# Kernel tuning notes

Measured on AMD Instinct MI355X. Metric: run time of the kernel, lower is better.

## Reference

```python
"""Hybrid streaming-encoder trunk: DEPTH post-norm (DeepNorm) layers, each a single
mixer sub-layer with two parallel token-mixer branches merged by per-channel
sigmoid gates (Griffin/Hawk-style merge):
  branch A: gated linear attention (GLA) with low-rank data-dependent decay,
            computed chunkwise (chunk-causal: bidirectional decay inside a
            64-frame chunk, recurrent state across chunks)
  branch B: multi-scale trailing-window pooling mixer (PoolFormer style)
Each branch is widened Mamba-style with a SiLU gate path from the shared input
projection.
Inputs : x (BATCH, SEQ, D_MODEL) float32 plus per-layer stacked weights.
Output : (BATCH, SEQ, D_MODEL).
"""
import jax, jax.numpy as jnp
from jax import lax
import numpy as np

D_MODEL = 1024
BATCH = 4
SEQ = 8192
DEPTH = 4

CHUNK = 64
GLA_HEADS = 4
GLA_DK = D_MODEL // 2
GLA_DV = D_MODEL
GLA_HEAD_DK = GLA_DK // GLA_HEADS
GLA_HEAD_DV = GLA_DV // GLA_HEADS
GATE_RANK = 16
GATE_TAU = 16.0
POOL_WIDTH = D_MODEL
POOL_WINDOWS = (2, 4, 8, 16)
POOL_GROUPS = len(POOL_WINDOWS)
POOL_GROUP_DIM = POOL_WIDTH // POOL_GROUPS
N_BRANCHES = 2
IN_SPLITS = (GLA_DK, GLA_DK, GLA_DV, GLA_DV, GATE_RANK, POOL_WIDTH, POOL_WIDTH, N_BRANCHES * D_MODEL)
IN_COLS = sum(IN_SPLITS)
IN_OFFSETS = tuple(int(v) for v in np.cumsum(IN_SPLITS)[:-1])
DEEPNORM_ALPHA = (2.0 * DEPTH) ** 0.25
DEEPNORM_BETA = (8.0 * DEPTH) ** -0.25
EPS = 1e-5


def _layernorm(x, g, b):
    x32 = x.astype(jnp.float32)
    mu = jnp.mean(x32, axis=-1, keepdims=True)
    var = jnp.mean(jnp.square(x32 - mu), axis=-1, keepdims=True)
    return ((x32 - mu) * lax.rsqrt(var + EPS) * g + b).astype(x.dtype)


def _gla_chunked(q, k, v, log_alpha):
    """q,k,log_alpha: (B,S,H,dk); v: (B,S,H,dv). Returns (B,S,H,dv) float32.
    Inter-chunk: S_c = diag(prod alpha) S_{c-1} + sum_s (k_s * decay_to_end) v_s^T.
    Intra-chunk (chunk-causal): weight q_t.(k_s * exp(-|G_t - G_s|)) for all t,s in chunk."""
    B, S, H, dk = q.shape
    dv = v.shape[-1]
    nc = S // CHUNK

    def to_chunks(a):
        return a.reshape(B, nc, CHUNK, H, a.shape[-1]).transpose(1, 0, 3, 2, 4)

    qc, kc, vc, lac = to_chunks(q), to_chunks(k), to_chunks(v), to_chunks(log_alpha)

    def step(state, inp):
        qb, kb, vb, lab = inp
        G = jnp.cumsum(lab, axis=2)
        decay = jnp.exp(-jnp.abs(G[:, :, :, None, :] - G[:, :, None, :, :]))
        scores = jnp.einsum('bhtd,bhsd,bhtsd->bhts', qb, kb, decay)
        o_intra = jnp.einsum('bhts,bhsv->bhtv', scores, vb)
        o_inter = jnp.einsum('bhtd,bhdv->bhtv', qb * jnp.exp(G), state)
        G_last = G[:, :, -1:, :]
        new_state = jnp.exp(G_last)[:, :, 0, :, None] * state + jnp.einsum(
            'bhsd,bhsv->bhdv', kb * jnp.exp(G_last - G), vb)
        return new_state, o_intra + o_inter

    state0 = jnp.zeros((B, H, dk, dv), jnp.float32)
    _, o = lax.scan(step, state0, (qc, kc, vc, lac))
    return o.transpose(1, 0, 3, 2, 4).reshape(B, S, H, dv)


def _multiscale_pool(u, w_grp, scale):
    """u: (B,S,POOL_WIDTH). Group g: trailing mean over POOL_WINDOWS[g] frames
    (cumulative-sum form, mean over available frames) minus the frame itself,
    then per-group linear map and per-channel scale."""
    B, S, _ = u.shape
    ug = u.astype(jnp.float32).reshape(B, S, POOL_GROUPS, POOL_GROUP_DIM)
    csum = jnp.cumsum(ug, axis=1)
    pos = jnp.arange(1, S + 1)
    means = []
    for g, w in enumerate(POOL_WINDOWS):
        c = csum[:, :, g]
        shifted = jnp.pad(c, ((0, 0), (w, 0), (0, 0)))[:, :S]
        cnt = jnp.minimum(pos, w).astype(jnp.float32)
        means.append((c - shifted) / cnt[None, :, None])
    pooled = jnp.stack(means, axis=2) - ug
    mixed = jnp.einsum('bsgi,gio->bsgo', pooled, w_grp)
    return mixed.reshape(B, S, POOL_WIDTH) * scale


def _layer(x, w_in, w_alpha_up, b_alpha, gla_norm_g, w_pool_grp, pool_scale,
           b_merge, w_proj_a, w_proj_b, w_out, ln_g, ln_b):
    B, S, _ = x.shape
    h = x @ w_in
    q, k, v, gate_a, alpha_low, pool_in, gate_b, merge_logits = jnp.split(h, IN_OFFSETS, axis=-1)

    log_alpha = jax.nn.log_sigmoid((alpha_low @ w_alpha_up + b_alpha).astype(jnp.float32)) / GATE_TAU
    qh = q.reshape(B, S, GLA_HEADS, GLA_HEAD_DK) * (GLA_HEAD_DK ** -0.5)
    kh = k.reshape(B, S, GLA_HEADS, GLA_HEAD_DK)
    vh = v.reshape(B, S, GLA_HEADS, GLA_HEAD_DV)
    lah = log_alpha.reshape(B, S, GLA_HEADS, GLA_HEAD_DK)
    o = _gla_chunked(qh, kh, vh, lah)
    o = o * lax.rsqrt(jnp.mean(jnp.square(o), axis=-1, keepdims=True) + EPS) * gla_norm_g
    y_a = o.reshape(B, S, GLA_DV).astype(x.dtype) * jax.nn.silu(gate_a)

    y_b = _multiscale_pool(pool_in, w_pool_grp, pool_scale).astype(x.dtype) * jax.nn.silu(gate_b)

    gates = jax.nn.sigmoid(merge_logits + b_merge)
    g_a, g_b = jnp.split(gates, N_BRANCHES, axis=-1)
    merged = g_a * (y_a @ w_proj_a) + g_b * (y_b @ w_proj_b)
    y = merged @ w_out

    return _layernorm(DEEPNORM_ALPHA * x + y, ln_g, ln_b)


def setup_inputs(seed: int = 0) -> dict:
    key = jax.random.key(seed)
    ks = jax.random.split(key, 14)
    f32 = jnp.float32
    nrm = lambda k, shape, s: jax.random.normal(k, shape, f32) * s
    return {
        "x": jax.random.normal(ks[0], (BATCH, SEQ, D_MODEL), f32),
        "w_in": nrm(ks[1], (DEPTH, D_MODEL, IN_COLS), D_MODEL ** -0.5),
        "w_alpha_up": nrm(ks[2], (DEPTH, GATE_RANK, GLA_DK), GATE_RANK ** -0.5),
        "b_alpha": nrm(ks[3], (DEPTH, GLA_DK), 0.01),
        "gla_norm_g": 1.0 + nrm(ks[4], (DEPTH, GLA_HEADS, GLA_HEAD_DV), 0.02),
        "w_pool_grp": nrm(ks[5], (DEPTH, POOL_GROUPS, POOL_GROUP_DIM, POOL_GROUP_DIM), POOL_GROUP_DIM ** -0.5),
        "pool_scale": 1.0 + nrm(ks[6], (DEPTH, POOL_WIDTH), 0.02),
        "b_merge": nrm(ks[7], (DEPTH, N_BRANCHES * D_MODEL), 0.01),
        "w_proj_a": nrm(ks[8], (DEPTH, GLA_DV, D_MODEL), DEEPNORM_BETA * GLA_DV ** -0.5),
        "w_proj_b": nrm(ks[9], (DEPTH, POOL_WIDTH, D_MODEL), DEEPNORM_BETA * POOL_WIDTH ** -0.5),
        "w_out": nrm(ks[10], (DEPTH, D_MODEL, D_MODEL), DEEPNORM_BETA * D_MODEL ** -0.5),
        "ln_g": 1.0 + nrm(ks[11], (DEPTH, D_MODEL), 0.02),
        "ln_b": nrm(ks[12], (DEPTH, D_MODEL), 0.01),
    }


def reference(x, w_in, w_alpha_up, b_alpha, gla_norm_g, w_pool_grp, pool_scale,
              b_merge, w_proj_a, w_proj_b, w_out, ln_g, ln_b):
    for l in range(DEPTH):
        x = _layer(x, w_in[l], w_alpha_up[l], b_alpha[l], gla_norm_g[l], w_pool_grp[l],
                   pool_scale[l], b_merge[l], w_proj_a[l], w_proj_b[l], w_out[l],
                   ln_g[l], ln_b[l])
    return x
```

## Files before the change

kernel.hip:

```cpp
#include <hip/hip_runtime.h>
#include <hip/hip_cooperative_groups.h>
#include <cstdio>
#include <cstdint>
namespace cg = cooperative_groups;

#ifndef N_LAUNCH_MODE
#define N_LAUNCH_MODE 0
#endif

#ifndef DUP_SP
#define DUP_SP -1
#endif
#ifndef SYNC_REPS
#define SYNC_REPS 1
#endif
#define LAS __attribute__((address_space(3)))
typedef unsigned short bf16_t;
typedef short bf16x8 __attribute__((ext_vector_type(8)));
typedef float f32x4 __attribute__((ext_vector_type(4)));
typedef float f32x2 __attribute__((ext_vector_type(2)));
typedef unsigned u32x4 __attribute__((ext_vector_type(4)));
typedef unsigned u32x2 __attribute__((ext_vector_type(2)));

constexpr int MTOK = 32768, DM = 1024, SEQ = 8192, DEPTH = 4, INC = 7184;
constexpr int NCH = 128;
constexpr float LN_EPS = 1e-5f;
constexpr float DN_ALPHA = 1.6817928305074290f;
constexpr float QSCALE = 0.08838834764831845f;
constexpr size_t UNITB = (size_t)MTOK * 1024 * 2;
constexpr size_t WS_X = 0, WS_QK = 1 * UNITB, WS_V = 2 * UNITB, WS_GA = 3 * UNITB, WS_GB = 4 * UNITB, WS_PIN = 5 * UNITB, WS_F1 = 6 * UNITB, WS_F2 = 7 * UNITB;
constexpr size_t WS_MG = WS_QK;
constexpr size_t WS_US = WS_PIN;
constexpr size_t WS_W1A = WS_F2;
constexpr size_t WS_WM = WS_W1A + (size_t)5120 * 1024 * 2;
constexpr size_t WS_WA = WS_WM + (size_t)2048 * 1024 * 2;
constexpr size_t WS_WB = WS_WA + (size_t)1024 * 1024 * 2;
constexpr size_t WS_WO = WS_WB + (size_t)1024 * 1024 * 2;
constexpr size_t WS_WG = WS_WO + (size_t)1024 * 1024 * 2;
constexpr size_t WS_AL = WS_WG + (size_t)4 * 256 * 256 * 2;
constexpr size_t WS_DF = WS_AL + (size_t)MTOK * 16 * 4;
constexpr size_t WS_BAR = WS_DF + (size_t)2048 * 128 * 4;
constexpr size_t BAR_BYTES = 16384;
constexpr size_t WS_END = WS_BAR + BAR_BYTES;
constexpr int LDS_PHASE = 131072, LDS_BYTES = LDS_PHASE + 64;

#define GAS __attribute__((address_space(1)))
template <class T> __device__ __forceinline__ T gld(const void* p) { return *(const GAS T*)p; }
template <class T> __device__ __forceinline__ void gst(void* p, const T v) { *(GAS T*)p = v; }
__device__ __forceinline__ unsigned cvt_pk_bf16(float lo, float hi) { unsigned r; asm volatile("v_cvt_pk_bf16_f32 %0, %1, %2" : "=v"(r) : "v"(lo), "v"(hi)); return r; }
__device__ __forceinline__ float bf_lo(unsigned w) { return __uint_as_float(w << 16); }
__device__ __forceinline__ float bf_hi(unsigned w) { return __uint_as_float(w & 0xffff0000u); }
__device__ __forceinline__ float bf2f(bf16_t b) { return __uint_as_float((unsigned)b << 16); }
__device__ __forceinline__ float sigmoidf_(float z) { return 1.0f / (1.0f + __expf(-z)); }
__device__ __forceinline__ float siluf_(float z) { return z / (1.0f + __expf(-z)); }

namespace pg8 {
constexpr int BM = 256, BK = 64, HALF = 128, HTB = HALF * BK * 2, STAGE_BYTES = 8 * HTB, NXCD = 8, WGM = 8;
__host__ __device__ __forceinline__ int lds_byte(int r, int c) { const int st = (r >> 4) * 2 + (c >> 5), rr = r & 15, cc = c & 31, ob = rr * 64 + cc * 2; return st * 1024 + (ob ^ (((ob >> 9) & 1) << 5)); }
__host__ __device__ __forceinline__ void stage_rc(int b, int& R, int& C) { const int st = b / 1024, sb = b % 1024, swz = sb ^ (((sb >> 9) & 1) << 5); R = (st >> 1) * 16 + swz / 64; C = (st & 1) * 32 + (swz % 64) / 2; }
__host__ __device__ __forceinline__ int perm32(int rho) { const int n = rho >> 4, i = rho & 15; return 8 * (i >> 2) + 4 * n + (i & 3); }

struct Unit { const char* A; const char* B; int pm, pn, kind, keep; };
struct Gemm { int lda, ldb, K; };

struct Sched {
    const char *A0, *A1, *B0, *B1; size_t a_pm, a_pn, b_pn; int nM, nN, nwg, G, c, chain;
    __device__ __forceinline__ bool next(int i, Unit& u) const {
        const int ti = (chain == 2) ? (i >> 1) : i, which = (chain == 2) ? (i & 1) : 0;
        const long L = (long)ti * G + c; if (L >= nwg) return false;
        int wgid = (int)L; { const int q = nwg / NXCD, r = nwg % NXCD, xcd = wgid % NXCD, off = wgid / NXCD; wgid = (xcd < r ? xcd * (q + 1) : r * (q + 1) + (xcd - r) * q) + off; }
        const int nig = WGM * nN, gid = wgid / nig, fm = gid * WGM, gsz = (nM - fm) < WGM ? (nM - fm) : WGM;
        u.pm = fm + ((wgid % nig) % gsz); u.pn = (wgid % nig) / gsz;
        u.A = (which ? A1 : A0) + (size_t)u.pm * a_pm + (size_t)u.pn * a_pn; u.B = (which ? B1 : B0) + (size_t)u.pn * b_pn;
        u.kind = which; u.keep = (chain == 2 && which == 0) ? 1 : 0; return true;
    }
};

template <class Epi>
__device__ __forceinline__ void gemm_phase(LAS unsigned char* lds, const int tid, const Gemm g, const Sched& S, const Epi& E) {
    const int wid = __builtin_amdgcn_readfirstlane(tid >> 6), lane = tid & 63, wr = wid >> 2, wc = wid & 3, fr = lane & 15, fq = lane >> 4;
    const int K = g.K, nt = K / BK;
    unsigned voffA[2], voffB[2];
#pragma unroll
    for (int i = 0; i < 2; ++i) { int R, C; stage_rc(tid * 16 + i * 8192, R, C); const int Rb = Epi::PERM ? ((R & ~31) + perm32(R & 31)) : R;
        voffA[i] = (unsigned)(R * g.lda + C) * 2u; voffB[i] = (unsigned)(Rb * g.ldb + C) * 2u; }
    const size_t kstep = (size_t)(BK * 2);
    const size_t hstepA = (size_t)HALF * g.lda * 2, hstepB = (size_t)HALF * g.ldb * 2;
    const unsigned ldsw = (unsigned)wid * 1024u;
    const int aoff = lds_byte(wr * 64 + fr, fq * 8), boff = lds_byte(wc * 32 + fr, fq * 8);
#define PG8_SA(b, h) (((b) * 2 + (h)) * HTB)
#define PG8_SB(b, h) ((4 + (b) * 2 + (h)) * HTB)
#define PG8_STAGE(bufoff, gbase, voff) do { _Pragma("unroll") for (int _i = 0; _i < 2; ++_i) \
        __builtin_amdgcn_global_load_lds((const unsigned*)((const char*)(gbase) + (voff)[_i]), (LAS unsigned*)(lds + (bufoff) + ldsw + _i * 8192), 16, 0, 0); } while (0)
#define PG8_LDA(dst, b, h) do { _Pragma("unroll") for (int m = 0; m < 4; ++m) _Pragma("unroll") for (int k = 0; k < 2; ++k) dst[m][k] = *(const LAS bf16x8*)(lds + PG8_SA(b, h) + aoff + m * 2048 + k * 1024); } while (0)
#define PG8_LDB(dst, b, h) do { _Pragma("unroll") for (int n = 0; n < 2; ++n) _Pragma("unroll") for (int k = 0; k < 2; ++k) dst[n][k] = *(const LAS bf16x8*)(lds + PG8_SB(b, h) + boff + n * 2048 + k * 1024); } while (0)
#define PG8_MMA(ai, bj, At, Bt) do { __builtin_amdgcn_s_setprio(1); _Pragma("unroll") for (int m = 0; m < 4; ++m) _Pragma("unroll") for (int n = 0; n < 2; ++n) _Pragma("unroll") for (int k = 0; k < 2; ++k) \
        acc[ai][bj][m][n] = __builtin_amdgcn_mfma_f32_16x16x32_bf16(Bt[n][k], At[m][k], acc[ai][bj][m][n], 0, 0, 0); __builtin_amdgcn_s_setprio(0); } while (0)
#define PG8_WAIT_V(n) asm volatile("s_waitcnt vmcnt(" #n ")" ::: "memory")
#define PG8_WAIT_L(n) asm volatile("s_waitcnt lgkmcnt(" #n ")" ::: "memory")
#define PG8_BAR __builtin_amdgcn_s_barrier()
#define PG8_SCHED __builtin_amdgcn_sched_barrier(0)
    Unit cur, nxt; int ui = 0;
    if (!S.next(0, cur)) return;
    f32x4 acc[2][2][4][2];
#pragma unroll
    for (int a = 0; a < 2; ++a)
#pragma unroll
        for (int b = 0; b < 2; ++b)
#pragma unroll
            for (int m = 0; m < 4; ++m)
#pragma unroll
                for (int n = 0; n < 2; ++n) acc[a][b][m][n] = (f32x4){0.f, 0.f, 0.f, 0.f};
    bf16x8 At[4][2], B0[2][2], B1[2][2];
    const char* cA = cur.A; const char* cB = cur.B;
    PG8_STAGE(PG8_SB(0, 0), cB, voffB); PG8_STAGE(PG8_SB(0, 1), cB + hstepB, voffB); PG8_STAGE(PG8_SA(0, 0), cA, voffA); PG8_STAGE(PG8_SA(0, 1), cA + hstepA, voffA);
    if (wr == 1) PG8_BAR;
    PG8_WAIT_V(2); PG8_BAR;
    PG8_STAGE(PG8_SB(1, 0), cB + kstep, voffB); PG8_STAGE(PG8_SA(1, 0), cA + kstep, voffA); PG8_STAGE(PG8_SB(1, 1), cB + hstepB + kstep, voffB);
    PG8_WAIT_V(6); PG8_BAR;
    for (;;) {
        const bool has_next = S.next(ui + 1, nxt);
        const char* nA = has_next ? nxt.A : cA; const char* nB = has_next ? nxt.B : cB;
        for (int t = 0; t < nt; t += 2) {
            const bool last = (t == nt - 2);
            const char* a1 = cA + (size_t)(t + 1) * kstep;
            const char* a2 = last ? nA : cA + (size_t)(t + 2) * kstep; const char* b2 = last ? nB : cB + (size_t)(t + 2) * kstep;
            const char* a3 = a2 + kstep; const char* b3 = b2 + kstep;
            PG8_LDB(B0, 0, 0); PG8_LDB(B1, 0, 1); PG8_SCHED; PG8_LDA(At, 0, 0); PG8_STAGE(PG8_SA(1, 1), a1 + hstepA, voffA);
            PG8_WAIT_V(8); PG8_WAIT_L(0); PG8_BAR; PG8_MMA(0, 0, At, B0); PG8_MMA(0, 1, At, B1); PG8_BAR; PG8_SCHED;
            PG8_LDA(At, 0, 1); PG8_STAGE(PG8_SB(0, 0), b2, voffB); PG8_STAGE(PG8_SB(0, 1), b2 + hstepB, voffB); PG8_STAGE(PG8_SA(0, 0), a2, voffA);
            PG8_WAIT_V(8); PG8_WAIT_L(0); PG8_BAR; PG8_MMA(1, 0, At, B0); PG8_MMA(1, 1, At, B1); PG8_BAR; PG8_SCHED;
            PG8_LDB(B0, 1, 0); PG8_LDB(B1, 1, 1); PG8_SCHED; PG8_LDA(At, 1, 0); PG8_STAGE(PG8_SA(0, 1), a2 + hstepA, voffA);
            PG8_WAIT_V(8); PG8_WAIT_L(0); PG8_BAR; PG8_MMA(0, 0, At, B0); PG8_MMA(0, 1, At, B1); PG8_BAR; PG8_SCHED;
            PG8_LDA(At, 1, 1); PG8_STAGE(PG8_SB(1, 0), b3, voffB); PG8_STAGE(PG8_SB(1, 1), b3 + hstepB, voffB); PG8_STAGE(PG8_SA(1, 0), a3, voffA);
            PG8_WAIT_V(8); PG8_WAIT_L(0); PG8_BAR; PG8_MMA(1, 0, At, B0); PG8_MMA(1, 1, At, B1); PG8_BAR; PG8_SCHED;
        }
        if (wr == 0) PG8_BAR;
        { int t2 = tid; asm volatile("" : "+v"(t2));
          const int l2 = t2 & 63; E(acc, cur, wr, wc, l2 & 15, l2 >> 4); }
        if (!has_next) break;
        if (!cur.keep) {
#pragma unroll
            for (int a = 0; a < 2; ++a)
#pragma unroll
                for (int b = 0; b < 2; ++b)
#pragma unroll
                    for (int m = 0; m < 4; ++m)
#pragma unroll
                        for (int n = 0; n < 2; ++n) acc[a][b][m][n] = (f32x4){0.f, 0.f, 0.f, 0.f};
        }
        cur = nxt; cA = nA; cB = nB; ++ui;
        if (wr == 1) PG8_BAR;
    }
    PG8_WAIT_V(0);
    PG8_BAR;
#undef PG8_SA
#undef PG8_SB
#undef PG8_STAGE
#undef PG8_LDA
#undef PG8_LDB
#undef PG8_MMA
#undef PG8_WAIT_V
#undef PG8_WAIT_L
#undef PG8_BAR
#undef PG8_SCHED
}

struct EpiSplit {
    static constexpr bool PERM = true;
    bf16_t* base;
    __device__ __forceinline__ void operator()(const f32x4 (&acc)[2][2][4][2], const Unit& u, int wr, int wc, int fr, int fq) const {
        const int row0 = u.pm * BM + wr * 64 + fr; const int colt = u.pn * BM; const int t = colt >> 10;
        bf16_t* b = base + (size_t)t * ((size_t)MTOK * 1024); const int col0 = (colt & 1023) + wc * 32 + 8 * fq;
#pragma unroll
        for (int ai = 0; ai < 2; ++ai)
#pragma unroll
            for (int m = 0; m < 4; ++m) { bf16_t* rowp = b + (size_t)(row0 + ai * HALF + m * 16) * 1024 + col0;
#pragma unroll
                for (int bj = 0; bj < 2; ++bj) { const f32x4 v0 = acc[ai][bj][m][0], v1 = acc[ai][bj][m][1];
                    u32x4 w; w.x = cvt_pk_bf16(v0[0], v0[1]); w.y = cvt_pk_bf16(v0[2], v0[3]); w.z = cvt_pk_bf16(v1[0], v1[1]); w.w = cvt_pk_bf16(v1[2], v1[3]);
                    gst<u32x4>(rowp + bj * HALF, w); } }
    }
};
struct EpiSig {
    static constexpr bool PERM = true;
    bf16_t* O; const float* bias;
    __device__ __forceinline__ void operator()(const f32x4 (&acc)[2][2][4][2], const Unit& u, int wr, int wc, int fr, int fq) const {
        const int row0 = u.pm * BM + wr * 64 + fr; const int col0 = u.pn * BM + wc * 32 + 8 * fq;
        f32x4 bv[2][2];
#pragma unroll
        for (int bj = 0; bj < 2; ++bj)
#pragma unroll
            for (int n = 0; n < 2; ++n) bv[bj][n] = gld<f32x4>(bias + col0 + bj * HALF + 4 * n);
#pragma unroll
        for (int ai = 0; ai < 2; ++ai)
#pragma unroll
            for (int m = 0; m < 4; ++m) { bf16_t* rowp = O + (size_t)(row0 + ai * HALF + m * 16) * 2048 + col0;
#pragma unroll
                for (int bj = 0; bj < 2; ++bj) { f32x4 v0 = acc[ai][bj][m][0] + bv[bj][0], v1 = acc[ai][bj][m][1] + bv[bj][1];
#pragma unroll
                    for (int j = 0; j < 4; ++j) { v0[j] = sigmoidf_(v0[j]); v1[j] = sigmoidf_(v1[j]); }
                    u32x4 w; w.x = cvt_pk_bf16(v0[0], v0[1]); w.y = cvt_pk_bf16(v0[2], v0[3]); w.z = cvt_pk_bf16(v1[0], v1[1]); w.w = cvt_pk_bf16(v1[2], v1[3]);
                    gst<u32x4>(rowp + bj * HALF, w); } }
    }
};
struct EpiPool {
    static constexpr bool PERM = true;
    bf16_t* GB; const float* scale;
    __device__ __forceinline__ void operator()(const f32x4 (&acc)[2][2][4][2], const Unit& u, int wr, int wc, int fr, int fq) const {
        const int row0 = u.pm * BM + wr * 64 + fr; const int col0 = u.pn * BM + wc * 32 + 8 * fq;
        f32x4 sv[2][2];
#pragma unroll
        for (int bj = 0; bj < 2; ++bj)
#pragma unroll
            for (int n = 0; n < 2; ++n) sv[bj][n] = gld<f32x4>(scale + col0 + bj * HALF + 4 * n);
#pragma unroll
        for (int ai = 0; ai < 2; ++ai)
#pragma unroll
            for (int m = 0; m < 4; ++m) { bf16_t* rowp = GB + (size_t)(row0 + ai * HALF + m * 16) * 1024 + col0;
#pragma unroll
                for (int bj = 0; bj < 2; ++bj) { const u32x4 gw = gld<u32x4>(rowp + bj * HALF);
                    f32x4 v0 = acc[ai][bj][m][0] * sv[bj][0], v1 = acc[ai][bj][m][1] * sv[bj][1];
                    v0[0] *= siluf_(bf_lo(gw.x)); v0[1] *= siluf_(bf_hi(gw.x)); v0[2] *= siluf_(bf_lo(gw.y)); v0[3] *= siluf_(bf_hi(gw.y));
                    v1[0] *= siluf_(bf_lo(gw.z)); v1[1] *= siluf_(bf_hi(gw.z)); v1[2] *= siluf_(bf_lo(gw.w)); v1[3] *= siluf_(bf_hi(gw.w));
                    u32x4 w; w.x = cvt_pk_bf16(v0[0], v0[1]); w.y = cvt_pk_bf16(v0[2], v0[3]); w.z = cvt_pk_bf16(v1[0], v1[1]); w.w = cvt_pk_bf16(v1[2], v1[3]);
                    gst<u32x4>(rowp + bj * HALF, w); } }
    }
};
struct EpiProj {
    static constexpr bool PERM = true;
    const bf16_t* MG; bf16_t* O;
    __device__ __forceinline__ void operator()(f32x4 (&acc)[2][2][4][2], const Unit& u, int wr, int wc, int fr, int fq) const {
        const int row0 = u.pm * BM + wr * 64 + fr; const int col0 = u.pn * BM + wc * 32 + 8 * fq;
        if (u.kind == 0) {
#pragma unroll
            for (int ai = 0; ai < 2; ++ai)
#pragma unroll
                for (int m = 0; m < 4; ++m) { const bf16_t* gp = MG + (size_t)(row0 + ai * HALF + m * 16) * 2048 + col0;
#pragma unroll
                    for (int bj = 0; bj < 2; ++bj) { const u32x4 ga = gld<u32x4>(gp + bj * HALF), gb = gld<u32x4>(gp + 1024 + bj * HALF);
                        f32x4& v0 = acc[ai][bj][m][0]; f32x4& v1 = acc[ai][bj][m][1];
                        v0[0] *= bf_lo(ga.x) * __builtin_amdgcn_rcpf(bf_lo(gb.x)); v0[1] *= bf_hi(ga.x) * __builtin_amdgcn_rcpf(bf_hi(gb.x));
                        v0[2] *= bf_lo(ga.y) * __builtin_amdgcn_rcpf(bf_lo(gb.y)); v0[3] *= bf_hi(ga.y) * __builtin_amdgcn_rcpf(bf_hi(gb.y));
                        v1[0] *= bf_lo(ga.z) * __builtin_amdgcn_rcpf(bf_lo(gb.z)); v1[1] *= bf_hi(ga.z) * __builtin_amdgcn_rcpf(bf_hi(gb.z));
                        v1[2] *= bf_lo(ga.w) * __builtin_amdgcn_rcpf(bf_lo(gb.w)); v1[3] *= bf_hi(ga.w) * __builtin_amdgcn_rcpf(bf_hi(gb.w)); } }
        } else {
#pragma unroll
            for (int ai = 0; ai < 2; ++ai)
#pragma unroll
                for (int m = 0; m < 4; ++m) { const size_t r = (size_t)(row0 + ai * HALF + m * 16); const bf16_t* gp = MG + r * 2048 + 1024 + col0; bf16_t* rowp = O + r * 1024 + col0;
#pragma unroll
                    for (int bj = 0; bj < 2; ++bj) { const u32x4 gb = gld<u32x4>(gp + bj * HALF);
                        const f32x4 v0 = acc[ai][bj][m][0], v1 = acc[ai][bj][m][1];
                        u32x4 w; w.x = cvt_pk_bf16(v0[0] * bf_lo(gb.x), v0[1] * bf_hi(gb.x)); w.y = cvt_pk_bf16(v0[2] * bf_lo(gb.y), v0[3] * bf_hi(gb.y));
                        w.z = cvt_pk_bf16(v1[0] * bf_lo(gb.z), v1[1] * bf_hi(gb.z)); w.w = cvt_pk_bf16(v1[2] * bf_lo(gb.w), v1[3] * bf_hi(gb.w));
                        gst<u32x4>(rowp + bj * HALF, w); } }
        }
    }
};
struct EpiOut {
    static constexpr bool PERM = false;
    const float* xres; float* out;
    __device__ __forceinline__ void operator()(const f32x4 (&acc)[2][2][4][2], const Unit& u, int wr, int wc, int fr, int fq) const {
        const int row0 = u.pm * BM + wr * 64 + fr, col0 = u.pn * BM + wc * 32 + 4 * fq;
#pragma unroll
        for (int ai = 0; ai < 2; ++ai)
#pragma unroll
            for (int m = 0; m < 4; ++m) { const size_t off = (size_t)(row0 + ai * HALF + m * 16) * 1024 + col0;
#pragma unroll
                for (int bj = 0; bj < 2; ++bj)
#pragma unroll
                    for (int n = 0; n < 2; ++n) { const f32x4 xs = gld<f32x4>(xres + off + bj * HALF + n * 16);
                        gst<f32x4>(out + off + bj * HALF + n * 16, xs * DN_ALPHA + acc[ai][bj][m][n]); } }
    }
};
}

struct Args { const float* in[13]; float* out; unsigned char* ws; int ph_lo, ph_hi; };
struct Ctx { int tid, lane, wave, G, bid; };

__device__ __forceinline__ float wave_sum(float v) {
#pragma unroll
    for (int o = 1; o < 64; o <<= 1) v += __shfl_xor(v, o);
    return v;
}

__device__ __forceinline__ void transpose_item(const float* W, int ld_src, int col0, int nblk, int K, bf16_t* WT, int row_off, LAS float* scr, int item, int lane) {
    const int kb = item / nblk, nb = item % nblk, k0 = 64 * kb, n0 = 32 * nb;
#pragma unroll 8
    for (int i = 0; i < 32; ++i) { const int kk = 2 * i + (lane >> 5); scr[kk * 33 + (lane & 31)] = gld<float>(W + (size_t)(k0 + kk) * ld_src + col0 + n0 + (lane & 31)); }
    asm volatile("s_waitcnt lgkmcnt(0)" ::: "memory");
    const int c = lane & 7;
#pragma unroll
    for (int j = 0; j < 4; ++j) { const int n = (lane >> 3) + 8 * j; const LAS float* s = scr + (8 * c) * 33 + n;
        u32x4 o; o.x = cvt_pk_bf16(s[0 * 33], s[1 * 33]); o.y = cvt_pk_bf16(s[2 * 33], s[3 * 33]); o.z = cvt_pk_bf16(s[4 * 33], s[5 * 33]); o.w = cvt_pk_bf16(s[6 * 33], s[7 * 33]);
        gst<u32x4>(WT + (size_t)(row_off + n0 + n) * K + k0 + 8 * c, o); }
    asm volatile("s_waitcnt lgkmcnt(0)" ::: "memory");
}
__device__ __forceinline__ void convert_weights(const Args& a, const Ctx& cx, LAS unsigned char* lds, int l) {
    LAS float* scr = (LAS float*)(lds + cx.wave * 8448);
    const int gw = cx.bid * 8 + cx.wave, NGW = cx.G * 8;
    unsigned char* ws = a.ws;
    const float* w_in = a.in[1] + (size_t)l * 1024 * INC;
    const float* w_pa = a.in[8] + (size_t)l * 1024 * 1024; const float* w_pb = a.in[9] + (size_t)l * 1024 * 1024; const float* w_o = a.in[10] + (size_t)l * 1024 * 1024;
    const float* w_g = a.in[5] + (size_t)l * 4 * 256 * 256;
    constexpr int I_A = 16 * 96, I_GB = 16 * 32, I_PIN = 16 * 32, I_M = 16 * 64, I_P = 16 * 32, I_G = 4 * 8;
    constexpr int NIT = I_A + I_GB + I_PIN + I_M + 3 * I_P + 4 * I_G;
    for (int it = gw; it < NIT; it += NGW) {
        int r = it;
        if (r < I_A) { transpose_item(w_in, INC, 0, 96, 1024, (bf16_t*)(ws + WS_W1A), 0, scr, r, cx.lane); continue; } r -= I_A;
        if (r < I_GB) { transpose_item(w_in, INC, 4112, 32, 1024, (bf16_t*)(ws + WS_W1A), 3072, scr, r, cx.lane); continue; } r -= I_GB;
        if (r < I_PIN) { transpose_item(w_in, INC, 3088, 32, 1024, (bf16_t*)(ws + WS_W1A), 4096, scr, r, cx.lane); continue; } r -= I_PIN;
        if (r < I_M) { transpose_item(w_in, INC, 5136, 64, 1024, (bf16_t*)(ws + WS_WM), 0, scr, r, cx.lane); continue; } r -= I_M;
        if (r < I_P) { transpose_item(w_pa, 1024, 0, 32, 1024, (bf16_t*)(ws + WS_WA), 0, scr, r, cx.lane); continue; } r -= I_P;
        if (r < I_P) { transpose_item(w_pb, 1024, 0, 32, 1024, (bf16_t*)(ws + WS_WB), 0, scr, r, cx.lane); continue; } r -= I_P;
        if (r < I_P) { transpose_item(w_o, 1024, 0, 32, 1024, (bf16_t*)(ws + WS_WO), 0, scr, r, cx.lane); continue; } r -= I_P;
        const int gi = r / I_G; r -= gi * I_G;
        transpose_item(w_g + (size_t)gi * 65536, 256, 0, 8, 256, (bf16_t*)(ws + WS_WG) + (size_t)gi * 65536, 0, scr, r, cx.lane);
    }
}

__device__ __forceinline__ void row_phase(const Ctx& cx, LAS unsigned char* lds, const float* src, float* dst, bf16_t* xbf, float* AL, const float* walpha  ,
                                          const float* lng, const float* lnb, bool do_ln) {
    LAS float* WT = (LAS float*)lds;
    if (AL) {
        for (int idx = cx.tid; idx < 16384; idx += 512) { const int k = idx >> 4, c = idx & 15; WT[c * 1028 + k] = gld<float>(walpha + (size_t)k * INC + c); }
    }
    __syncthreads();
    const int gw = cx.bid * 8 + cx.wave, NGW = cx.G * 8, lane = cx.lane;
    f32x4 gj[4], bj[4];
#pragma unroll
    for (int j = 0; j < 4; ++j) { gj[j] = (f32x4){1.f, 1.f, 1.f, 1.f}; bj[j] = (f32x4){0.f, 0.f, 0.f, 0.f}; }
    if (do_ln) {
#pragma unroll
        for (int j = 0; j < 4; ++j) { gj[j] = gld<f32x4>(lng + 256 * j + 4 * lane); bj[j] = gld<f32x4>(lnb + 256 * j + 4 * lane); }
    }
    for (int rg = gw; rg < MTOK / 4; rg += NGW) {
        const size_t m0 = (size_t)rg * 4;
        f32x4 v[4][4];
#pragma unroll
        for (int r = 0; r < 4; ++r)
#pragma unroll
            for (int j = 0; j < 4; ++j) v[r][j] = gld<f32x4>(src + (m0 + r) * 1024 + 256 * j + 4 * lane);
        if (do_ln) {
#pragma unroll
            for (int r = 0; r < 4; ++r) {
                float s = 0.f;
#pragma unroll
                for (int j = 0; j < 4; ++j) s += (v[r][j][0] + v[r][j][1]) + (v[r][j][2] + v[r][j][3]);
                const float mean = wave_sum(s) * (1.f / 1024.f); float s2 = 0.f;
#pragma unroll
                for (int j = 0; j < 4; ++j) { v[r][j] = v[r][j] - mean; s2 += (v[r][j][0] * v[r][j][0] + v[r][j][1] * v[r][j][1]) + (v[r][j][2] * v[r][j][2] + v[r][j][3] * v[r][j][3]); }
                const float rstd = 1.0f / sqrtf(wave_sum(s2) * (1.f / 1024.f) + LN_EPS);
#pragma unroll
                for (int j = 0; j < 4; ++j) { v[r][j] = v[r][j] * rstd * gj[j] + bj[j]; gst<f32x4>(dst + (m0 + r) * 1024 + 256 * j + 4 * lane, v[r][j]); }
            }
        }
        if (xbf) {
#pragma unroll
            for (int r = 0; r < 4; ++r)
#pragma unroll
                for (int j = 0; j < 4; ++j) { u32x2 w; w.x = cvt_pk_bf16(v[r][j][0], v[r][j][1]); w.y = cvt_pk_bf16(v[r][j][2], v[r][j][3]);
                    gst<u32x2>(xbf + (m0 + r) * 1024 + 256 * j + 4 * lane, w); }
        }
        if (AL) {
            float acc[64];
#pragma unroll
            for (int i = 0; i < 64; ++i) acc[i] = 0.f;
#pragma unroll
            for (int c = 0; c < 16; ++c)
#pragma unroll
                for (int j = 0; j < 4; ++j) { const f32x4 w = *(const LAS f32x4*)(WT + c * 1028 + 256 * j + 4 * lane);
#pragma unroll
                    for (int r = 0; r < 4; ++r) acc[r * 16 + c] += (v[r][j][0] * w[0] + v[r][j][1] * w[1]) + (v[r][j][2] * w[2] + v[r][j][3] * w[3]); }
#pragma unroll
            for (int h = 32; h >= 1; h >>= 1) {
                const bool up = (lane & h) != 0;
#pragma unroll
                for (int i = 0; i < h; ++i) { const float keep = up ? acc[i + h] : acc[i]; const float send = up ? acc[i] : acc[i + h]; acc[i] = keep + __shfl_xor(send, h); }
            }
            gst<float>(AL + m0 * 16 + lane, acc[0]);
        }
    }
}

__device__ __forceinline__ void unpack8(const u32x4 w, float (&f)[8]) { f[0] = bf_lo(w.x); f[1] = bf_hi(w.x); f[2] = bf_lo(w.y); f[3] = bf_hi(w.y); f[4] = bf_lo(w.z); f[5] = bf_hi(w.z); f[6] = bf_lo(w.w); f[7] = bf_hi(w.w); }
__device__ __forceinline__ void pool_phase(const Ctx& cx, const bf16_t* pin, bf16_t* pooled) {
    const int NT = (MTOK / 32) * 128;
    for (int q = cx.bid * 512 + cx.tid; q < NT; q += cx.G * 512) {
        const int cg8 = q & 127, seg = q >> 7; const int g = cg8 >> 5; const int w = 2 << g;
        const int t0 = seg * 32, pos0 = t0 & (SEQ - 1);
        const bf16_t* base = pin + (size_t)t0 * 1024 + cg8 * 8;
        float sum[8];
#pragma unroll
        for (int e = 0; e < 8; ++e) sum[e] = 0.f;
        for (int j = 1; j < w; ++j) if (pos0 - j >= 0) { float f[8]; unpack8(gld<u32x4>(base - (size_t)j * 1024), f);
#pragma unroll
            for (int e = 0; e < 8; ++e) sum[e] += f[e]; }
        for (int i = 0; i < 32; ++i) {
            const int pos = pos0 + i; float x[8]; unpack8(gld<u32x4>(base + (size_t)i * 1024), x);
#pragma unroll
            for (int e = 0; e < 8; ++e) sum[e] += x[e];
            if (i > 0 && pos - w >= 0) { float f[8]; unpack8(gld<u32x4>(base + (size_t)(i - w) * 1024), f);
#pragma unroll
                for (int e = 0; e < 8; ++e) sum[e] -= f[e]; }
            const int cnt = (pos + 1 < w) ? (pos + 1) : w; const float inv = 1.0f / (float)cnt;
            u32x4 o; o.x = cvt_pk_bf16(sum[0] * inv - x[0], sum[1] * inv - x[1]); o.y = cvt_pk_bf16(sum[2] * inv - x[2], sum[3] * inv - x[3]);
            o.z = cvt_pk_bf16(sum[4] * inv - x[4], sum[5] * inv - x[5]); o.w = cvt_pk_bf16(sum[6] * inv - x[6], sum[7] * inv - x[7]);
            gst<u32x4>(pooled + (size_t)(t0 + i) * 1024 + cg8 * 8, o);
        }
    }
}

constexpr int L_AL = 0, L_GL = 4096, L_RS = 6144, L_KT = 8192  , L_VT1 = 26624  ;
constexpr int L_QA = 8192, L_KA = 25600, L_QB = 43008, L_KB = 60416, L_VT3 = 77824, L_P = 114688;

__device__ __forceinline__ void gla_G(LAS unsigned char* lds, const float* wup  , float bias, int d, int tg, float (&g)[16], float& total) {
    const LAS float* AL_s = (const LAS float*)(lds + L_AL); LAS float* GL_s = (LAS float*)(lds + L_GL);
    float w[16];
#pragma unroll
    for (int r = 0; r < 16; ++r) w[r] = gld<float>(wup + r * 512);
    float run = 0.f;
#pragma unroll
    for (int tt = 0; tt < 16; ++tt) {
        const LAS f32x4* ap = (const LAS f32x4*)(AL_s + (tg * 16 + tt) * 16);
        const f32x4 a0 = ap[0], a1 = ap[1], a2 = ap[2], a3 = ap[3];
        float z = bias;
        z += a0[0] * w[0]; z += a0[1] * w[1]; z += a0[2] * w[2]; z += a0[3] * w[3];
        z += a1[0] * w[4]; z += a1[1] * w[5]; z += a1[2] * w[6]; z += a1[3] * w[7];
        z += a2[0] * w[8]; z += a2[1] * w[9]; z += a2[2] * w[10]; z += a2[3] * w[11];
        z += a3[0] * w[12]; z += a3[1] * w[13]; z += a3[2] * w[14]; z += a3[3] * w[15];
        const float ls = fminf(z, 0.f) - __logf(1.0f + __expf(-fabsf(z)));
        run += ls * (1.0f / 16.0f);
        g[tt] = run;
    }
    GL_s[tg * 128 + d] = run;
    __syncthreads();
    const float p0 = GL_s[d], p1 = GL_s[128 + d], p2 = GL_s[256 + d], p3 = GL_s[384 + d];
    const float prefix = (tg > 0 ? p0 : 0.f) + (tg > 1 ? p1 : 0.f) + (tg > 2 ? p2 : 0.f);
    total = (p0 + p1) + (p2 + p3);
#pragma unroll
    for (int tt = 0; tt < 16; ++tt) g[tt] += prefix;
}
__device__ __forceinline__ void gla_stage(const Ctx& cx, LAS unsigned char* lds, int vt_off, const float* AL, const bf16_t* Vb, int row0, int h) {
    if (cx.tid < 256) ((LAS f32x4*)(lds + L_AL))[cx.tid] = gld<f32x4>(AL + (size_t)row0 * 16 + cx.tid * 4);
    LAS unsigned* VT32 = (LAS unsigned*)(lds + vt_off);
#pragma unroll
    for (int i = 0; i < 2; ++i) {
        const int q = cx.tid + 512 * i, tp = q & 31, ng = q >> 5;
        const bf16_t* vp = Vb + (size_t)(row0 + 2 * tp) * 1024 + h * 256 + ng * 8;
        const u32x4 r0 = gld<u32x4>(vp), r1 = gld<u32x4>(vp + 1024);
#pragma unroll
        for (int j = 0; j < 4; ++j) {
            VT32[(ng * 8 + 2 * j) * 36 + tp] = (r0[j] & 0xffffu) | (r1[j] << 16);
            VT32[(ng * 8 + 2 * j + 1) * 36 + tp] = (r0[j] >> 16) | (r1[j] & 0xffff0000u);
        }
    }
}

__device__ __forceinline__ void gla_p1(const Args& a, const Ctx& cx, LAS unsigned char* lds, int l) {
    unsigned char* ws = a.ws;
    const float* AL = (const float*)(ws + WS_AL); const bf16_t* QKb = (const bf16_t*)(ws + WS_QK); const bf16_t* Vb = (const bf16_t*)(ws + WS_V);
    unsigned char* US = ws + WS_US; float* DF = (float*)(ws + WS_DF);
    const float* Wup = a.in[2] + (size_t)l * 16 * 512; const float* balpha = a.in[3] + (size_t)l * 512;
    const int tid = cx.tid, lane = cx.lane, wv = cx.wave, fr = lane & 15, fq = lane >> 4;
    for (int it = cx.bid; it < 2048; it += cx.G) {
        const int b = it >> 9, c = (it >> 2) & 127, h = it & 3; const int row0 = b * SEQ + c * 64; const int slot = (b * 4 + h) * NCH + c;
        __syncthreads();
        gla_stage(cx, lds, L_VT1, AL, Vb, row0, h);
        __syncthreads();
        const int d = tid & 127, tg = tid >> 7;
        float g[16], total;
        gla_G(lds, Wup + h * 128 + d, gld<float>(balpha + h * 128 + d), d, tg, g, total);
        const bf16_t* kp = QKb + (size_t)(row0 + tg * 16) * 1024 + 512 + h * 128 + d;
        unsigned pk[8];
#pragma unroll
        for (int tt = 0; tt < 16; tt += 2) { const float k0 = bf2f(gld<bf16_t>(kp + (size_t)tt * 1024)) * __expf(total - g[tt]), k1 = bf2f(gld<bf16_t>(kp + (size_t)(tt + 1) * 1024)) * __expf(total - g[tt + 1]); pk[tt >> 1] = cvt_pk_bf16(k0, k1); }
        LAS u32x4* kt = (LAS u32x4*)(lds + L_KT + d * 144 + tg * 32);
        kt[0] = (u32x4){pk[0], pk[1], pk[2], pk[3]}; kt[1] = (u32x4){pk[4], pk[5], pk[6], pk[7]};
        if (tg == 0) gst<float>(DF + (size_t)slot * 128 + d, __expf(total));
        __syncthreads();
        f32x4 acc[8][2];
#pragma unroll
        for (int dt = 0; dt < 8; ++dt) { acc[dt][0] = (f32x4){0.f, 0.f, 0.f, 0.f}; acc[dt][1] = (f32x4){0.f, 0.f, 0.f, 0.f}; }
#pragma unroll
        for (int ks = 0; ks < 2; ++ks) {
            bf16x8 bfr[2];
#pragma unroll
            for (int nn = 0; nn < 2; ++nn) bfr[nn] = *(const LAS bf16x8*)(lds + L_VT1 + ((2 * wv + nn) * 16 + fr) * 144 + ks * 64 + fq * 16);
#pragma unroll
            for (int dt = 0; dt < 8; ++dt) { const bf16x8 af = *(const LAS bf16x8*)(lds + L_KT + (dt * 16 + fr) * 144 + ks * 64 + fq * 16);
#pragma unroll
                for (int nn = 0; nn < 2; ++nn) acc[dt][nn] = __builtin_amdgcn_mfma_f32_16x16x32_bf16(af, bfr[nn], acc[dt][nn], 0, 0, 0); }
        }
        unsigned char* up = US + (size_t)slot * 65536;
#pragma unroll
        for (int dt = 0; dt < 8; ++dt)
#pragma unroll
            for (int nn = 0; nn < 2; ++nn) { u32x2 o; o.x = cvt_pk_bf16(acc[dt][nn][0], acc[dt][nn][1]); o.y = cvt_pk_bf16(acc[dt][nn][2], acc[dt][nn][3]);
                gst<u32x2>(up + ((2 * wv + nn) * 16 + fr) * 256 + (dt * 16 + fq * 4) * 2, o); }
    }
}
__device__ __forceinline__ void gla_p2(const Args& a, const Ctx& cx) {
    unsigned char* US = a.ws + WS_US; const float* DF = (const float*)(a.ws + WS_DF);
    for (int q = cx.bid * 512 + cx.tid; q < 16 * 8192; q += cx.G * 512) {
        const int bh = q >> 13, within = q & 8191; const int dq = within & 31;
        unsigned char* p = US + (size_t)bh * NCH * 65536 + (size_t)within * 8;
        const float* dfp = DF + (size_t)bh * NCH * 128 + dq * 4;
        float s0 = 0.f, s1 = 0.f, s2 = 0.f, s3 = 0.f;
        for (int cb = 0; cb < NCH; cb += 16) {
            u32x2 u[16]; f32x4 df[16];
#pragma unroll
            for (int i = 0; i < 16; ++i) { u[i] = gld<u32x2>(p + (size_t)(cb + i) * 65536); df[i] = gld<f32x4>(dfp + (size_t)(cb + i) * 128); }
#pragma unroll
            for (int i = 0; i < 16; ++i) {
                s0 = df[i][0] * s0 + bf_lo(u[i].x); s1 = df[i][1] * s1 + bf_hi(u[i].x); s2 = df[i][2] * s2 + bf_lo(u[i].y); s3 = df[i][3] * s3 + bf_hi(u[i].y);
                u32x2 o; o.x = cvt_pk_bf16(s0, s1); o.y = cvt_pk_bf16(s2, s3);
                gst<u32x2>(p + (size_t)(cb + i) * 65536, o);
            }
        }
    }
}
__device__ __forceinline__ void gla_p3(const Args& a, const Ctx& cx, LAS unsigned char* lds, int l) {
    unsigned char* ws = a.ws;
    const float* AL = (const float*)(ws + WS_AL); const bf16_t* QKb = (const bf16_t*)(ws + WS_QK); const bf16_t* Vb = (const bf16_t*)(ws + WS_V);
    const unsigned char* US = ws + WS_US; bf16_t* GA = (bf16_t*)(ws + WS_GA);
    const float* Wup = a.in[2] + (size_t)l * 16 * 512; const float* balpha = a.in[3] + (size_t)l * 512; const float* gnorm = a.in[4] + (size_t)l * 1024;
    const int tid = cx.tid, lane = cx.lane, wv = cx.wave, fr = lane & 15, fq = lane >> 4;
    for (int it = cx.bid; it < 2048; it += cx.G) {
        const int b = it >> 9, c = (it >> 2) & 127, h = it & 3; const int row0 = b * SEQ + c * 64; const int slot = (b * 4 + h) * NCH + c;
        __syncthreads();
        gla_stage(cx, lds, L_VT3, AL, Vb, row0, h);
        __syncthreads();
        const int d = tid & 127, tg = tid >> 7;
        float g[16], total;
        gla_G(lds, Wup + h * 128 + d, gld<float>(balpha + h * 128 + d), d, tg, g, total);
        {
            const bf16_t* qp = QKb + (size_t)(row0 + tg * 16) * 1024 + h * 128 + d; const bf16_t* kp = qp + 512;
            LAS bf16_t* QA = (LAS bf16_t*)(lds + L_QA); LAS bf16_t* KA = (LAS bf16_t*)(lds + L_KA); LAS bf16_t* QB = (LAS bf16_t*)(lds + L_QB); LAS bf16_t* KB = (LAS bf16_t*)(lds + L_KB);
#pragma unroll
            for (int tt = 0; tt < 16; ++tt) {
                const float qv = bf2f(gld<bf16_t>(qp + (size_t)tt * 1024)) * QSCALE, kv = bf2f(gld<bf16_t>(kp + (size_t)tt * 1024)); const float eg = __expf(g[tt]), ei = __expf(-g[tt]);
                const int o = (tg * 16 + tt) * 136 + d;
                const unsigned w0 = cvt_pk_bf16(qv * eg, kv * ei), w1 = cvt_pk_bf16(qv * ei, kv * eg);
                QA[o] = (bf16_t)(w0 & 0xffffu); KA[o] = (bf16_t)(w0 >> 16); QB[o] = (bf16_t)(w1 & 0xffffu); KB[o] = (bf16_t)(w1 >> 16);
            }
        }
        __syncthreads();
#pragma unroll
        for (int x = 0; x < 2; ++x) {
            const int tile = 2 * wv + x, ti = tile >> 2, si = tile & 3;
            f32x4 a1 = (f32x4){0.f, 0.f, 0.f, 0.f}, a2 = (f32x4){0.f, 0.f, 0.f, 0.f};
            if (ti >= si) {
#pragma unroll
                for (int ks = 0; ks < 4; ++ks) { const bf16x8 af = *(const LAS bf16x8*)(lds + L_KA + (si * 16 + fr) * 272 + ks * 64 + fq * 16), bfv = *(const LAS bf16x8*)(lds + L_QA + (ti * 16 + fr) * 272 + ks * 64 + fq * 16);
                    a1 = __builtin_amdgcn_mfma_f32_16x16x32_bf16(af, bfv, a1, 0, 0, 0); }
            }
            if (ti <= si) {
#pragma unroll
                for (int ks = 0; ks < 4; ++ks) { const bf16x8 af = *(const LAS bf16x8*)(lds + L_KB + (si * 16 + fr) * 272 + ks * 64 + fq * 16), bfv = *(const LAS bf16x8*)(lds + L_QB + (ti * 16 + fr) * 272 + ks * 64 + fq * 16);
                    a2 = __builtin_amdgcn_mfma_f32_16x16x32_bf16(af, bfv, a2, 0, 0, 0); }
            }
            const int t = ti * 16 + fr, s0 = si * 16 + fq * 4;
            const float p0 = (t >= s0) ? a1[0] : a2[0], p1 = (t >= s0 + 1) ? a1[1] : a2[1], p2 = (t >= s0 + 2) ? a1[2] : a2[2], p3 = (t >= s0 + 3) ? a1[3] : a2[3];
            u32x2 o; o.x = cvt_pk_bf16(p0, p1); o.y = cvt_pk_bf16(p2, p3);
            *(LAS u32x2*)(lds + L_P + t * 144 + s0 * 2) = o;
        }
        __syncthreads();
        const int ti = wv & 3, nh = wv >> 2;
        f32x4 acc[8];
#pragma unroll
        for (int i = 0; i < 8; ++i) acc[i] = (f32x4){0.f, 0.f, 0.f, 0.f};
        bf16x8 bP[2], bQ[4];
#pragma unroll
        for (int ks = 0; ks < 2; ++ks) bP[ks] = *(const LAS bf16x8*)(lds + L_P + (ti * 16 + fr) * 144 + ks * 64 + fq * 16);
#pragma unroll
        for (int ks = 0; ks < 4; ++ks) bQ[ks] = *(const LAS bf16x8*)(lds + L_QA + (ti * 16 + fr) * 272 + ks * 64 + fq * 16);
        const unsigned char* sp = US + (size_t)(c > 0 ? slot - 1 : slot) * 65536;
#pragma unroll
        for (int nt = 0; nt < 8; ++nt) {
            const int n = (nh * 8 + nt) * 16 + fr;
#pragma unroll
            for (int ks = 0; ks < 2; ++ks) { const bf16x8 af = *(const LAS bf16x8*)(lds + L_VT3 + n * 144 + ks * 64 + fq * 16); acc[nt] = __builtin_amdgcn_mfma_f32_16x16x32_bf16(af, bP[ks], acc[nt], 0, 0, 0); }
            if (c > 0) {
#pragma unroll
                for (int ks = 0; ks < 4; ++ks) { const bf16x8 af = gld<bf16x8>(sp + n * 256 + ks * 64 + fq * 16); acc[nt] = __builtin_amdgcn_mfma_f32_16x16x32_bf16(af, bQ[ks], acc[nt], 0, 0, 0); }
            }
        }
        float ss = 0.f;
#pragma unroll
        for (int nt = 0; nt < 8; ++nt) ss += (acc[nt][0] * acc[nt][0] + acc[nt][1] * acc[nt][1]) + (acc[nt][2] * acc[nt][2] + acc[nt][3] * acc[nt][3]);
        ss += __shfl_xor(ss, 16); ss += __shfl_xor(ss, 32);
        LAS float* RS = (LAS float*)(lds + L_RS);
        const int t = ti * 16 + fr;
        if (fq == 0) RS[t * 2 + nh] = ss;
        __syncthreads();
        const float rinv = 1.0f / sqrtf((RS[t * 2] + RS[t * 2 + 1]) * (1.0f / 256.0f) + LN_EPS);
        bf16_t* gp = GA + (size_t)(row0 + t) * 1024 + h * 256;
#pragma unroll
        for (int nt = 0; nt < 8; ++nt) {
            const int n0 = (nh * 8 + nt) * 16 + fq * 4;
            const f32x4 gn = gld<f32x4>(gnorm + h * 256 + n0);
            const u32x2 gw = gld<u32x2>(gp + n0);
            const float y0 = acc[nt][0] * rinv * gn[0] * siluf_(bf_lo(gw.x)), y1 = acc[nt][1] * rinv * gn[1] * siluf_(bf_hi(gw.x));
            const float y2 = acc[nt][2] * rinv * gn[2] * siluf_(bf_lo(gw.y)), y3 = acc[nt][3] * rinv * gn[3] * siluf_(bf_hi(gw.y));
            u32x2 o; o.x = cvt_pk_bf16(y0, y1); o.y = cvt_pk_bf16(y2, y3);
            gst<u32x2>(gp + n0, o);
        }
    }
}


#define XB_TMO      128
#define XB_XCNT(j)  (256  + 64 * (j))
#define XB_XSUB(j)  (1280 + 64 * (j))
#define XB_XGEN(j)  (2304 + 64 * (j))
#define XB_TOP      3328
#define XB_TOPGEN   3392
#define XCD_BAR_WORDS 3456
#define XB_SPIN_CAP (1u << 22)
__device__ __forceinline__ unsigned xb_ld(unsigned* p)              { return __hip_atomic_load(p, __ATOMIC_RELAXED, __HIP_MEMORY_SCOPE_AGENT); }
__device__ __forceinline__ unsigned xb_add(unsigned* p, unsigned v) { return __hip_atomic_fetch_add(p, v, __ATOMIC_RELAXED, __HIP_MEMORY_SCOPE_AGENT); }
__device__ __forceinline__ unsigned xb_xcc_id() { return (unsigned)__builtin_amdgcn_s_getreg((3 << 11) | 20) & 0xFu; }
#define XB_SPIN(cond, bar) do { unsigned _sp = 0; while (cond) { __builtin_amdgcn_s_sleep(1); \
    if ((++_sp & 255u) == 0u) { if (xb_ld(&(bar)[XB_TMO])) break; if (_sp > XB_SPIN_CAP) { atomicAdd(&(bar)[XB_TMO], 1u); break; } } } } while (0)
struct XcdBarrier { unsigned* bar; unsigned x; volatile LAS unsigned* st; };
__device__ __forceinline__ XcdBarrier xcd_barrier_post(unsigned* bar, volatile LAS unsigned* st) {
    XcdBarrier b; b.bar = bar; b.x = xb_xcc_id(); b.st = st;
    if (threadIdx.x == 0) (void)xb_add(&bar[XB_XCNT(b.x)], 1u);
    return b;
}
__device__ __forceinline__ void xcd_barrier_complete(unsigned* bar, unsigned x, unsigned& nloc, unsigned& nx) {
    const unsigned G = gridDim.x * gridDim.y * gridDim.z;
    unsigned sum, cnt, mine, sp = 0u;
    for (;;) {
        sum = 0u; cnt = 0u; mine = 0u;
#pragma unroll
        for (unsigned j = 0; j < 16; ++j) { const unsigned c = xb_ld(&bar[XB_XCNT(j)]); sum += c; cnt += (c > 0u) ? 1u : 0u; mine = (j == x) ? c : mine; }
        if (sum == G) break;
        __builtin_amdgcn_s_sleep(1);
        if ((++sp & 255u) == 0u) { if (xb_ld(&bar[XB_TMO])) break; if (sp > XB_SPIN_CAP) { atomicAdd(&bar[XB_TMO], 1u); break; } }
    }
    nloc = mine > 0u ? mine : 1u; nx = cnt > 0u ? cnt : 1u;
}
__device__ __forceinline__ void xcd_barrier(const XcdBarrier& b) {
    asm volatile("s_waitcnt vmcnt(0)" ::: "memory");
    __syncthreads();
    if (threadIdx.x == 0) {
        unsigned* bar; { const unsigned long long v = (unsigned long long)b.bar;
            unsigned lo = (unsigned)__builtin_amdgcn_readfirstlane((unsigned)v), hi = (unsigned)__builtin_amdgcn_readfirstlane((unsigned)(v >> 32));
            asm volatile("" : "+s"(lo), "+s"(hi)); bar = (unsigned*)(((unsigned long long)hi << 32) | lo); }
        __builtin_amdgcn_s_waitcnt(0);
        unsigned nloc = b.st[0], nx = b.st[1];
        if (nloc == 0u) { xcd_barrier_complete(bar, b.x, nloc, nx); b.st[0] = nloc; b.st[1] = nx; }
        const unsigned old = xb_add(&bar[XB_XSUB(b.x)], 1u);
        const unsigned gen = old / nloc;
        if (old + 1u == (gen + 1u) * nloc) {
            __builtin_amdgcn_fence(__ATOMIC_RELEASE, "agent");
            asm volatile("s_waitcnt vmcnt(0)" ::: "memory");
            const unsigned og = xb_add(&bar[XB_TOP], 1u);
            const unsigned tg = og / nx;
            if (og + 1u == (tg + 1u) * nx) xb_add(&bar[XB_TOPGEN], 1u);
            else XB_SPIN(xb_ld(&bar[XB_TOPGEN]) == tg, bar);
            __builtin_amdgcn_fence(__ATOMIC_ACQUIRE, "agent");
            xb_add(&bar[XB_XGEN(b.x)], 1u);
            asm volatile("s_waitcnt vmcnt(0)" ::: "memory");
        } else {
            XB_SPIN(xb_ld(&bar[XB_XGEN(b.x)]) == gen, bar);
            __builtin_amdgcn_fence(__ATOMIC_ACQUIRE, "agent");
            asm volatile("s_waitcnt vmcnt(0)" ::: "memory");
        }
    }
    __syncthreads();
}

constexpr int PH_PER_LAYER = 10, N_PHASES = 1 + DEPTH * PH_PER_LAYER;

__device__ __forceinline__ void run_phase(const Args& a, const Ctx& cx, LAS unsigned char* lds, int ph) {
    unsigned char* ws = a.ws;
    if (ph == 0) {
        convert_weights(a, cx, lds, 0);
        __syncthreads();
        row_phase(cx, lds, a.in[0], nullptr, (bf16_t*)(ws + WS_X), (float*)(ws + WS_AL), a.in[1] + 3072, nullptr, nullptr, false);
        return;
    }
    const int l = (ph - 1) / PH_PER_LAYER; int sp = (ph - 1) % PH_PER_LAYER;
#ifdef ONLY_SP
    sp = ONLY_SP;
#endif
    pg8::Sched S; S.G = cx.G; S.c = cx.bid; S.chain = 1; S.A1 = nullptr; S.B1 = nullptr; S.a_pn = 0; S.nM = MTOK / 256;
    switch (sp) {
    case 0: {
        S.A0 = (const char*)(ws + WS_X); S.B0 = (const char*)(ws + WS_W1A); S.a_pm = (size_t)256 * 1024 * 2; S.b_pn = (size_t)256 * 1024 * 2; S.nN = 20; S.nwg = S.nM * S.nN;
        pg8::EpiSplit E{(bf16_t*)(ws + WS_QK)};
        pg8::gemm_phase<pg8::EpiSplit>(lds, cx.tid, pg8::Gemm{1024, 1024, 1024}, S, E);
    } break;
    case 1: pool_phase(cx, (const bf16_t*)(ws + WS_PIN), (bf16_t*)(ws + WS_F1)); break;
    case 2: {
        S.A0 = (const char*)(ws + WS_F1); S.B0 = (const char*)(ws + WS_WG); S.a_pm = (size_t)256 * 1024 * 2; S.a_pn = 256 * 2; S.b_pn = (size_t)65536 * 2; S.nN = 4; S.nwg = S.nM * S.nN;
        pg8::EpiPool E{(bf16_t*)(ws + WS_GB), a.in[6] + (size_t)l * 1024};
        pg8::gemm_phase<pg8::EpiPool>(lds, cx.tid, pg8::Gemm{1024, 256, 256}, S, E);
    } break;
    case 3: gla_p1(a, cx, lds, l); break;
    case 4: gla_p2(a, cx); break;
    case 5: gla_p3(a, cx, lds, l); break;
    case 6: {
        S.A0 = (const char*)(ws + WS_X); S.B0 = (const char*)(ws + WS_WM); S.a_pm = (size_t)256 * 1024 * 2; S.b_pn = (size_t)256 * 1024 * 2; S.nN = 8; S.nwg = S.nM * S.nN;
        pg8::EpiSig E{(bf16_t*)(ws + WS_MG), a.in[7] + (size_t)l * 2048};
        pg8::gemm_phase<pg8::EpiSig>(lds, cx.tid, pg8::Gemm{1024, 1024, 1024}, S, E);
    } break;
    case 7: {
        S.chain = 2; S.A0 = (const char*)(ws + WS_GA); S.A1 = (const char*)(ws + WS_GB); S.B0 = (const char*)(ws + WS_WA); S.B1 = (const char*)(ws + WS_WB);
        S.a_pm = (size_t)256 * 1024 * 2; S.b_pn = (size_t)256 * 1024 * 2; S.nN = 4; S.nwg = S.nM * S.nN;
        pg8::EpiProj E{(const bf16_t*)(ws + WS_MG), (bf16_t*)(ws + WS_PIN)};
        pg8::gemm_phase<pg8::EpiProj>(lds, cx.tid, pg8::Gemm{1024, 1024, 1024}, S, E);
    } break;
    case 8: {
        S.A0 = (const char*)(ws + WS_PIN); S.B0 = (const char*)(ws + WS_WO); S.a_pm = (size_t)256 * 1024 * 2; S.b_pn = (size_t)256 * 1024 * 2; S.nN = 4; S.nwg = S.nM * S.nN;
        pg8::EpiOut E{l == 0 ? a.in[0] : a.out, a.out};
        pg8::gemm_phase<pg8::EpiOut>(lds, cx.tid, pg8::Gemm{1024, 1024, 1024}, S, E);
    } break;
    default: {
        const bool more = (l + 1 < DEPTH);
        if (more) { convert_weights(a, cx, lds, l + 1); __syncthreads(); }
        row_phase(cx, lds, a.out, a.out, more ? (bf16_t*)(ws + WS_X) : nullptr, more ? (float*)(ws + WS_AL) : nullptr,
                  a.in[1] + (size_t)(more ? l + 1 : l) * 1024 * INC + 3072, a.in[11] + (size_t)l * 1024, a.in[12] + (size_t)l * 1024, true);
    } break;
    }
}

__global__ void __launch_bounds__(512, 2) mega_fwd(Args a) {
    extern __shared__ __attribute__((aligned(16))) unsigned char lds_raw[];
    LAS unsigned char* lds = (LAS unsigned char*)lds_raw;
    cg::grid_group grid = cg::this_grid();
    if (threadIdx.x < 16) ((LAS unsigned*)(lds + LDS_PHASE))[threadIdx.x] = 0u;
    __syncthreads();
    const XcdBarrier bar = xcd_barrier_post((unsigned*)(a.ws + WS_BAR), (volatile LAS unsigned*)(lds + LDS_PHASE));
    constexpr int PPL = PH_PER_LAYER + (DUP_SP >= 0 ? 1 : 0);
    for (int idx = a.ph_lo; idx < a.ph_hi; ++idx) {
        if (idx > a.ph_lo) { if (a.ph_lo < 0) grid.sync();
            for (int r = 0; r < SYNC_REPS; ++r) xcd_barrier(bar); }
        int ph = 0;
        if (idx > 0) { const int l = (idx - 1) / PPL, e = (idx - 1) % PPL; const int sp = (DUP_SP >= 0 && e > DUP_SP) ? e - 1 : e; ph = 1 + l * PH_PER_LAYER + sp; }
        int tid = threadIdx.x; asm volatile("" : "+v"(tid));
        Ctx cx; cx.tid = tid; cx.lane = tid & 63; cx.wave = __builtin_amdgcn_readfirstlane(tid >> 6); cx.G = gridDim.x; cx.bid = blockIdx.x;
        Args b = a;
#pragma unroll
        for (int i = 0; i < 13; ++i) asm volatile("" : "+s"(b.in[i]));
        asm volatile("" : "+s"(b.out)); asm volatile("" : "+s"(b.ws));
        run_phase(b, cx, lds, ph);
    }
}

extern "C" void kernel_launch(void* const* d_in, const int* in_sizes, int n_in, void* d_out, int out_size, void* d_ws, size_t ws_size, hipStream_t stream) {
    static int grid = 0;
    if (grid == 0) {
        if (n_in != 13 || in_sizes[0] != MTOK * DM || out_size != MTOK * DM || ws_size < WS_END) {
            fprintf(stderr, "kernel_launch: unexpected shapes (n_in %d, in0 %d, out %d, ws %zu, need %zu); nothing launched\n", n_in, n_in > 0 ? in_sizes[0] : -1, out_size, ws_size, (size_t)WS_END); grid = -1; return; }
        int dev = 0, cus = 0, per_cu = 0;
        if (hipGetDevice(&dev) != hipSuccess || hipDeviceGetAttribute(&cus, hipDeviceAttributeMultiprocessorCount, dev) != hipSuccess) { grid = -1; return; }
        if (hipFuncSetAttribute((const void*)mega_fwd, hipFuncAttributeMaxDynamicSharedMemorySize, LDS_BYTES) != hipSuccess) { fprintf(stderr, "kernel_launch: hipFuncSetAttribute failed\n"); grid = -1; return; }
        if (hipOccupancyMaxActiveBlocksPerMultiprocessor(&per_cu, (const void*)mega_fwd, 512, LDS_BYTES) != hipSuccess || per_cu < 1) { fprintf(stderr, "kernel_launch: occupancy query says %d\n", per_cu); per_cu = 1; }
        (void)hipGetLastError();
        grid = cus;
    }
    if (grid < 0) return;
    Args a{};
    for (int i = 0; i < 13; ++i) a.in[i] = (const float*)d_in[i];
    a.out = (float*)d_out; a.ws = (unsigned char*)d_ws;
#if N_LAUNCH_MODE == 1
    for (int ph = 0; ph < N_PHASES; ++ph) {
        a.ph_lo = ph; a.ph_hi = ph + 1;
        hipLaunchKernelGGL(mega_fwd, dim3(grid), dim3(512), LDS_BYTES, stream, a);
    }
#else
    if (hipMemsetAsync((unsigned char*)d_ws + WS_BAR, 0, BAR_BYTES, stream) != hipSuccess) { fprintf(stderr, "kernel_launch: memset of barrier words failed\n"); return; }
    a.ph_lo = 0; a.ph_hi = 1 + DEPTH * (PH_PER_LAYER + (DUP_SP >= 0 ? 1 : 0));
    void* args[] = {&a};
    hipError_t e = hipLaunchCooperativeKernel((const void*)mega_fwd, dim3(grid), dim3(512), args, LDS_BYTES, stream);
    if (e != hipSuccess) fprintf(stderr, "cooperative launch failed: %s (grid %d)\n", hipGetErrorString(e), grid);
#endif
}
```

Measured before the change: 5.488 ms.

## Prefetch next GLA chunk stage into registers and hoist per-chunk global loads

The GLA phases now load the next work item's alpha and V tiles into registers while the current item computes, then write them to LDS at the top of the next iteration. This software pipelining is meant to hide global load latency. The q/k values, decay weights and inter-chunk state fragments are also loaded up front, and phase 3 is re-tiled so each wave handles two row tiles over four column tiles. Other changes read kernel arguments directly from the kernarg segment, use unsigned offset addressing, and add a 'dry' flag for a duplicate-phase timing mode, at the cost of higher register pressure.

Result: faster. 5.001 ms (-8.9%).

```diff
diff --git a/kernel.hip b/kernel.hip
--- a/kernel.hip
+++ b/kernel.hip
@@ -47,6 +47,8 @@
 #define GAS __attribute__((address_space(1)))
 template <class T> __device__ __forceinline__ T gld(const void* p) { return *(const GAS T*)p; }
 template <class T> __device__ __forceinline__ void gst(void* p, const T v) { *(GAS T*)p = v; }
+template <class T> __device__ __forceinline__ T gldo(const void* ubase, unsigned off) { return *(const GAS T*)((const GAS char*)ubase + off); }
+template <class T> __device__ __forceinline__ void gsto(void* ubase, unsigned off, const T v) { *(GAS T*)((GAS char*)ubase + off) = v; }
 __device__ __forceinline__ unsigned cvt_pk_bf16(float lo, float hi) { unsigned r; asm volatile("v_cvt_pk_bf16_f32 %0, %1, %2" : "=v"(r) : "v"(lo), "v"(hi)); return r; }
 __device__ __forceinline__ float bf_lo(unsigned w) { return __uint_as_float(w << 16); }
 __device__ __forceinline__ float bf_hi(unsigned w) { return __uint_as_float(w & 0xffff0000u); }
@@ -206,7 +208,7 @@
 };
 struct EpiPool {
     static constexpr bool PERM = true;
-    bf16_t* GB; const float* scale;
+    bf16_t* GB; const float* scale; bool dry;
     __device__ __forceinline__ void operator()(const f32x4 (&acc)[2][2][4][2], const Unit& u, int wr, int wc, int fr, int fq) const {
         const int row0 = u.pm * BM + wr * 64 + fr; const int col0 = u.pn * BM + wc * 32 + 8 * fq;
         f32x4 sv[2][2];
@@ -224,7 +226,7 @@
                     v0[0] *= siluf_(bf_lo(gw.x)); v0[1] *= siluf_(bf_hi(gw.x)); v0[2] *= siluf_(bf_lo(gw.y)); v0[3] *= siluf_(bf_hi(gw.y));
                     v1[0] *= siluf_(bf_lo(gw.z)); v1[1] *= siluf_(bf_hi(gw.z)); v1[2] *= siluf_(bf_lo(gw.w)); v1[3] *= siluf_(bf_hi(gw.w));
                     u32x4 w; w.x = cvt_pk_bf16(v0[0], v0[1]); w.y = cvt_pk_bf16(v0[2], v0[3]); w.z = cvt_pk_bf16(v1[0], v1[1]); w.w = cvt_pk_bf16(v1[2], v1[3]);
-                    gst<u32x4>(rowp + bj * HALF, w); } }
+                    if (!dry) gst<u32x4>(rowp + bj * HALF, w); } }
     }
 };
 struct EpiProj {
@@ -260,7 +262,7 @@
 };
 struct EpiOut {
     static constexpr bool PERM = false;
-    const float* xres; float* out;
+    const float* xres; float* out; bool dry;
     __device__ __forceinline__ void operator()(const f32x4 (&acc)[2][2][4][2], const Unit& u, int wr, int wc, int fr, int fq) const {
         const int row0 = u.pm * BM + wr * 64 + fr, col0 = u.pn * BM + wc * 32 + 4 * fq;
 #pragma unroll
@@ -271,12 +273,13 @@
                 for (int bj = 0; bj < 2; ++bj)
 #pragma unroll
                     for (int n = 0; n < 2; ++n) { const f32x4 xs = gld<f32x4>(xres + off + bj * HALF + n * 16);
-                        gst<f32x4>(out + off + bj * HALF + n * 16, xs * DN_ALPHA + acc[ai][bj][m][n]); } }
+                        if (!dry) gst<f32x4>(out + off + bj * HALF + n * 16, xs * DN_ALPHA + acc[ai][bj][m][n]); } }
     }
 };
 }
 
 struct Args { const float* in[13]; float* out; unsigned char* ws; int ph_lo, ph_hi; };
+typedef const __attribute__((address_space(4))) Args CArgs;
 struct Ctx { int tid, lane, wave, G, bid; };
 
 __device__ __forceinline__ float wave_sum(float v) {
@@ -297,7 +300,7 @@
         gst<u32x4>(WT + (size_t)(row_off + n0 + n) * K + k0 + 8 * c, o); }
     asm volatile("s_waitcnt lgkmcnt(0)" ::: "memory");
 }
-__device__ __forceinline__ void convert_weights(const Args& a, const Ctx& cx, LAS unsigned char* lds, int l) {
+__device__ __forceinline__ void convert_weights(CArgs& a, const Ctx& cx, LAS unsigned char* lds, int l) {
     LAS float* scr = (LAS float*)(lds + cx.wave * 8448);
     const int gw = cx.bid * 8 + cx.wave, NGW = cx.G * 8;
     unsigned char* ws = a.ws;
@@ -321,7 +324,7 @@
 }
 
 __device__ __forceinline__ void row_phase(const Ctx& cx, LAS unsigned char* lds, const float* src, float* dst, bf16_t* xbf, float* AL, const float* walpha  ,
-                                          const float* lng, const float* lnb, bool do_ln) {
+                                          const float* lng, const float* lnb, bool do_ln, bool dry = false) {
     LAS float* WT = (LAS float*)lds;
     if (AL) {
         for (int idx = cx.tid; idx < 16384; idx += 512) { const int k = idx >> 4, c = idx & 15; WT[c * 1028 + k] = gld<float>(walpha + (size_t)k * INC + c); }
@@ -353,7 +356,7 @@
                 for (int j = 0; j < 4; ++j) { v[r][j] = v[r][j] - mean; s2 += (v[r][j][0] * v[r][j][0] + v[r][j][1] * v[r][j][1]) + (v[r][j][2] * v[r][j][2] + v[r][j][3] * v[r][j][3]); }
                 const float rstd = 1.0f / sqrtf(wave_sum(s2) * (1.f / 1024.f) + LN_EPS);
 #pragma unroll
-                for (int j = 0; j < 4; ++j) { v[r][j] = v[r][j] * rstd * gj[j] + bj[j]; gst<f32x4>(dst + (m0 + r) * 1024 + 256 * j + 4 * lane, v[r][j]); }
+                for (int j = 0; j < 4; ++j) { v[r][j] = v[r][j] * rstd * gj[j] + bj[j]; if (!dry) gst<f32x4>(dst + (m0 + r) * 1024 + 256 * j + 4 * lane, v[r][j]); }
             }
         }
         if (xbf) {
@@ -361,7 +364,7 @@
             for (int r = 0; r < 4; ++r)
 #pragma unroll
                 for (int j = 0; j < 4; ++j) { u32x2 w; w.x = cvt_pk_bf16(v[r][j][0], v[r][j][1]); w.y = cvt_pk_bf16(v[r][j][2], v[r][j][3]);
-                    gst<u32x2>(xbf + (m0 + r) * 1024 + 256 * j + 4 * lane, w); }
+                    if (!dry) gst<u32x2>(xbf + (m0 + r) * 1024 + 256 * j + 4 * lane, w); }
         }
         if (AL) {
             float acc[64];
@@ -379,7 +382,7 @@
 #pragma unroll
                 for (int i = 0; i < h; ++i) { const float keep = up ? acc[i + h] : acc[i]; const float send = up ? acc[i] : acc[i + h]; acc[i] = keep + __shfl_xor(send, h); }
             }
-            gst<float>(AL + m0 * 16 + lane, acc[0]);
+            if (!dry) gst<float>(AL + m0 * 16 + lane, acc[0]);
         }
     }
 }
@@ -415,11 +418,8 @@
 constexpr int L_AL = 0, L_GL = 4096, L_RS = 6144, L_KT = 8192  , L_VT1 = 26624  ;
 constexpr int L_QA = 8192, L_KA = 25600, L_QB = 43008, L_KB = 60416, L_VT3 = 77824, L_P = 114688;
 
-__device__ __forceinline__ void gla_G(LAS unsigned char* lds, const float* wup  , float bias, int d, int tg, float (&g)[16], float& total) {
+__device__ __forceinline__ void gla_G(LAS unsigned char* lds, const float (&w)[16], float bias, int d, int tg, float (&g)[16], float& total) {
     const LAS float* AL_s = (const LAS float*)(lds + L_AL); LAS float* GL_s = (LAS float*)(lds + L_GL);
-    float w[16];
-#pragma unroll
-    for (int r = 0; r < 16; ++r) w[r] = gld<float>(wup + r * 512);
     float run = 0.f;
 #pragma unroll
     for (int tt = 0; tt < 16; ++tt) {
@@ -442,14 +442,24 @@
 #pragma unroll
     for (int tt = 0; tt < 16; ++tt) g[tt] += prefix;
 }
-__device__ __forceinline__ void gla_stage(const Ctx& cx, LAS unsigned char* lds, int vt_off, const float* AL, const bf16_t* Vb, int row0, int h) {
-    if (cx.tid < 256) ((LAS f32x4*)(lds + L_AL))[cx.tid] = gld<f32x4>(AL + (size_t)row0 * 16 + cx.tid * 4);
-    LAS unsigned* VT32 = (LAS unsigned*)(lds + vt_off);
+__device__ __forceinline__ void gla_load_stage(const Ctx& cx, const float* AL, const bf16_t* Vb, int it, f32x4& alr, u32x4 (&vr)[2][2]) {
+    const int b = it >> 9, c = (it >> 2) & 127, h = it & 3; const int row0 = b * SEQ + c * 64;
+    if (cx.tid < 256) alr = gldo<f32x4>(AL + (size_t)row0 * 16, (unsigned)cx.tid * 16u);
+    const bf16_t* vb = Vb + (size_t)row0 * 1024 + h * 256;
 #pragma unroll
     for (int i = 0; i < 2; ++i) {
         const int q = cx.tid + 512 * i, tp = q & 31, ng = q >> 5;
-        const bf16_t* vp = Vb + (size_t)(row0 + 2 * tp) * 1024 + h * 256 + ng * 8;
-        const u32x4 r0 = gld<u32x4>(vp), r1 = gld<u32x4>(vp + 1024);
+        const unsigned off = (unsigned)((2 * tp) * 1024 + ng * 8) * 2u;
+        vr[i][0] = gldo<u32x4>(vb, off); vr[i][1] = gldo<u32x4>(vb, off + 2048u);
+    }
+}
+__device__ __forceinline__ void gla_write_stage(const Ctx& cx, LAS unsigned char* lds, int vt_off, const f32x4& alr, const u32x4 (&vr)[2][2]) {
+    if (cx.tid < 256) ((LAS f32x4*)(lds + L_AL))[cx.tid] = alr;
+    LAS unsigned* VT32 = (LAS unsigned*)(lds + vt_off);
+#pragma unroll
+    for (int i = 0; i < 2; ++i) {
+        const int q = cx.tid + 512 * i, tp = q & 31, ng = q >> 5;
+        const u32x4 r0 = vr[i][0], r1 = vr[i][1];
 #pragma unroll
         for (int j = 0; j < 4; ++j) {
             VT32[(ng * 8 + 2 * j) * 36 + tp] = (r0[j] & 0xffffu) | (r1[j] << 16);
@@ -458,27 +468,37 @@
     }
 }
 
-__device__ __forceinline__ void gla_p1(const Args& a, const Ctx& cx, LAS unsigned char* lds, int l) {
+__device__ __forceinline__ void gla_p1(CArgs& a, const Ctx& cx, LAS unsigned char* lds, int l) {
     unsigned char* ws = a.ws;
     const float* AL = (const float*)(ws + WS_AL); const bf16_t* QKb = (const bf16_t*)(ws + WS_QK); const bf16_t* Vb = (const bf16_t*)(ws + WS_V);
     unsigned char* US = ws + WS_US; float* DF = (float*)(ws + WS_DF);
     const float* Wup = a.in[2] + (size_t)l * 16 * 512; const float* balpha = a.in[3] + (size_t)l * 512;
     const int tid = cx.tid, lane = cx.lane, wv = cx.wave, fr = lane & 15, fq = lane >> 4;
+    const int d = tid & 127, tg = tid >> 7;
+    f32x4 alr = (f32x4){0.f, 0.f, 0.f, 0.f}; u32x4 vr[2][2];
+    float w[16], bias = 0.f; int prev_h = -1;
+    if (cx.bid < 2048) gla_load_stage(cx, AL, Vb, cx.bid, alr, vr);
     for (int it = cx.bid; it < 2048; it += cx.G) {
         const int b = it >> 9, c = (it >> 2) & 127, h = it & 3; const int row0 = b * SEQ + c * 64; const int slot = (b * 4 + h) * NCH + c;
         __syncthreads();
-        gla_stage(cx, lds, L_VT1, AL, Vb, row0, h);
+        gla_write_stage(cx, lds, L_VT1, alr, vr);
         __syncthreads();
-        const int d = tid & 127, tg = tid >> 7;
+        const bf16_t* kb = QKb + (size_t)row0 * 1024 + 512 + h * 128; const unsigned koff = (unsigned)(tg * 16 * 1024 + d) * 2u;
+        bf16_t kraw[16];
+#pragma unroll
+        for (int tt = 0; tt < 16; ++tt) kraw[tt] = gldo<bf16_t>(kb + (size_t)tt * 1024, koff);
+        if (h != prev_h) { prev_h = h; bias = gldo<float>(balpha + h * 128, (unsigned)d * 4u);
+#pragma unroll
+            for (int r = 0; r < 16; ++r) w[r] = gldo<float>(Wup + r * 512 + h * 128, (unsigned)d * 4u); }
+        if (it + cx.G < 2048) gla_load_stage(cx, AL, Vb, it + cx.G, alr, vr);
         float g[16], total;
-        gla_G(lds, Wup + h * 128 + d, gld<float>(balpha + h * 128 + d), d, tg, g, total);
-        const bf16_t* kp = QKb + (size_t)(row0 + tg * 16) * 1024 + 512 + h * 128 + d;
+        gla_G(lds, w, bias, d, tg, g, total);
         unsigned pk[8];
 #pragma unroll
-        for (int tt = 0; tt < 16; tt += 2) { const float k0 = bf2f(gld<bf16_t>(kp + (size_t)tt * 1024)) * __expf(total - g[tt]), k1 = bf2f(gld<bf16_t>(kp + (size_t)(tt + 1) * 1024)) * __expf(total - g[tt + 1]); pk[tt >> 1] = cvt_pk_bf16(k0, k1); }
+        for (int tt = 0; tt < 16; tt += 2) { const float k0 = bf2f(kraw[tt]) * __expf(total - g[tt]), k1 = bf2f(kraw[tt + 1]) * __expf(total - g[tt + 1]); pk[tt >> 1] = cvt_pk_bf16(k0, k1); }
         LAS u32x4* kt = (LAS u32x4*)(lds + L_KT + d * 144 + tg * 32);
         kt[0] = (u32x4){pk[0], pk[1], pk[2], pk[3]}; kt[1] = (u32x4){pk[4], pk[5], pk[6], pk[7]};
-        if (tg == 0) gst<float>(DF + (size_t)slot * 128 + d, __expf(total));
+        if (tg == 0) gsto<float>(DF + (size_t)slot * 128, (unsigned)d * 4u, __expf(total));
         __syncthreads();
         f32x4 acc[8][2];
 #pragma unroll
@@ -498,10 +518,10 @@
         for (int dt = 0; dt < 8; ++dt)
 #pragma unroll
             for (int nn = 0; nn < 2; ++nn) { u32x2 o; o.x = cvt_pk_bf16(acc[dt][nn][0], acc[dt][nn][1]); o.y = cvt_pk_bf16(acc[dt][nn][2], acc[dt][nn][3]);
-                gst<u32x2>(up + ((2 * wv + nn) * 16 + fr) * 256 + (dt * 16 + fq * 4) * 2, o); }
-    }
-}
-__device__ __forceinline__ void gla_p2(const Args& a, const Ctx& cx) {
+                gsto<u32x2>(up + ((2 * wv + nn) * 16) * 256 + (dt * 16) * 2, (unsigned)(fr * 256 + fq * 8), o); }
+    }
+}
+__device__ __forceinline__ void gla_p2(CArgs& a, const Ctx& cx, bool dry) {
     unsigned char* US = a.ws + WS_US; const float* DF = (const float*)(a.ws + WS_DF);
     for (int q = cx.bid * 512 + cx.tid; q < 16 * 8192; q += cx.G * 512) {
         const int bh = q >> 13, within = q & 8191; const int dq = within & 31;
@@ -516,31 +536,49 @@
             for (int i = 0; i < 16; ++i) {
                 s0 = df[i][0] * s0 + bf_lo(u[i].x); s1 = df[i][1] * s1 + bf_hi(u[i].x); s2 = df[i][2] * s2 + bf_lo(u[i].y); s3 = df[i][3] * s3 + bf_hi(u[i].y);
                 u32x2 o; o.x = cvt_pk_bf16(s0, s1); o.y = cvt_pk_bf16(s2, s3);
-                gst<u32x2>(p + (size_t)(cb + i) * 65536, o);
+                if (!dry) gst<u32x2>(p + (size_t)(cb + i) * 65536, o);
             }
         }
     }
 }
-__device__ __forceinline__ void gla_p3(const Args& a, const Ctx& cx, LAS unsigned char* lds, int l) {
+__device__ __forceinline__ void gla_p3(CArgs& a, const Ctx& cx, LAS unsigned char* lds, int l, bool dry) {
     unsigned char* ws = a.ws;
     const float* AL = (const float*)(ws + WS_AL); const bf16_t* QKb = (const bf16_t*)(ws + WS_QK); const bf16_t* Vb = (const bf16_t*)(ws + WS_V);
     const unsigned char* US = ws + WS_US; bf16_t* GA = (bf16_t*)(ws + WS_GA);
     const float* Wup = a.in[2] + (size_t)l * 16 * 512; const float* balpha = a.in[3] + (size_t)l * 512; const float* gnorm = a.in[4] + (size_t)l * 1024;
     const int tid = cx.tid, lane = cx.lane, wv = cx.wave, fr = lane & 15, fq = lane >> 4;
+    const int d = tid & 127, tg = tid >> 7;
+    const int tp = wv & 1, nq = wv >> 1;
+    f32x4 alr = (f32x4){0.f, 0.f, 0.f, 0.f}; u32x4 vr[2][2];
+    if (cx.bid < 2048) gla_load_stage(cx, AL, Vb, cx.bid, alr, vr);
     for (int it = cx.bid; it < 2048; it += cx.G) {
         const int b = it >> 9, c = (it >> 2) & 127, h = it & 3; const int row0 = b * SEQ + c * 64; const int slot = (b * 4 + h) * NCH + c;
         __syncthreads();
-        gla_stage(cx, lds, L_VT3, AL, Vb, row0, h);
+        gla_write_stage(cx, lds, L_VT3, alr, vr);
         __syncthreads();
-        const int d = tid & 127, tg = tid >> 7;
+        const bf16_t* qb = QKb + (size_t)row0 * 1024 + h * 128; const unsigned qoff = (unsigned)(tg * 16 * 1024 + d) * 2u;
+        bf16_t qraw[16], kraw[16];
+#pragma unroll
+        for (int tt = 0; tt < 16; ++tt) { qraw[tt] = gldo<bf16_t>(qb + (size_t)tt * 1024, qoff); kraw[tt] = gldo<bf16_t>(qb + 512 + (size_t)tt * 1024, qoff); }
+        const unsigned char* sp = US + (size_t)(c > 0 ? slot - 1 : slot) * 65536 + nq * 64 * 256; const unsigned soff = (unsigned)(fr * 256 + fq * 16);
+        bf16x8 sf[4][4];
+        if (c > 0) {
+#pragma unroll
+            for (int nt = 0; nt < 4; ++nt)
+#pragma unroll
+                for (int ks = 0; ks < 4; ++ks) sf[nt][ks] = gldo<bf16x8>(sp + nt * 4096 + ks * 64, soff);
+        }
         float g[16], total;
-        gla_G(lds, Wup + h * 128 + d, gld<float>(balpha + h * 128 + d), d, tg, g, total);
+        {   float w[16]; const float bias = gldo<float>(balpha + h * 128, (unsigned)d * 4u);
+#pragma unroll
+            for (int r = 0; r < 16; ++r) w[r] = gldo<float>(Wup + r * 512 + h * 128, (unsigned)d * 4u);
+            if (it + cx.G < 2048) gla_load_stage(cx, AL, Vb, it + cx.G, alr, vr);
+            gla_G(lds, w, bias, d, tg, g, total); }
         {
-            const bf16_t* qp = QKb + (size_t)(row0 + tg * 16) * 1024 + h * 128 + d; const bf16_t* kp = qp + 512;
             LAS bf16_t* QA = (LAS bf16_t*)(lds + L_QA); LAS bf16_t* KA = (LAS bf16_t*)(lds + L_KA); LAS bf16_t* QB = (LAS bf16_t*)(lds + L_QB); LAS bf16_t* KB = (LAS bf16_t*)(lds + L_KB);
 #pragma unroll
             for (int tt = 0; tt < 16; ++tt) {
-                const float qv = bf2f(gld<bf16_t>(qp + (size_t)tt * 1024)) * QSCALE, kv = bf2f(gld<bf16_t>(kp + (size_t)tt * 1024)); const float eg = __expf(g[tt]), ei = __expf(-g[tt]);
+                const float qv = bf2f(qraw[tt]) * QSCALE, kv = bf2f(kraw[tt]); const float eg = __expf(g[tt]), ei = __expf(-g[tt]);
                 const int o = (tg * 16 + tt) * 136 + d;
                 const unsigned w0 = cvt_pk_bf16(qv * eg, kv * ei), w1 = cvt_pk_bf16(qv * ei, kv * eg);
                 QA[o] = (bf16_t)(w0 & 0xffffu); KA[o] = (bf16_t)(w0 >> 16); QB[o] = (bf16_t)(w1 & 0xffffu); KB[o] = (bf16_t)(w1 >> 16);
@@ -549,67 +587,85 @@
         __syncthreads();
 #pragma unroll
         for (int x = 0; x < 2; ++x) {
-            const int tile = 2 * wv + x, ti = tile >> 2, si = tile & 3;
+            const int tile = 2 * wv + x, tix = tile >> 2, si = tile & 3;
             f32x4 a1 = (f32x4){0.f, 0.f, 0.f, 0.f}, a2 = (f32x4){0.f, 0.f, 0.f, 0.f};
-            if (ti >= si) {
-#pragma unroll
-                for (int ks = 0; ks < 4; ++ks) { const bf16x8 af = *(const LAS bf16x8*)(lds + L_KA + (si * 16 + fr) * 272 + ks * 64 + fq * 16), bfv = *(const LAS bf16x8*)(lds + L_QA + (ti * 16 + fr) * 272 + ks * 64 + fq * 16);
+            if (tix >= si) {
+#pragma unroll
+                for (int ks = 0; ks < 4; ++ks) { const bf16x8 af = *(const LAS bf16x8*)(lds + L_KA + (si * 16 + fr) * 272 + ks * 64 + fq * 16), bfv = *(const LAS bf16x8*)(lds + L_QA + (tix * 16 + fr) * 272 + ks * 64 + fq * 16);
                     a1 = __builtin_amdgcn_mfma_f32_16x16x32_bf16(af, bfv, a1, 0, 0, 0); }
             }
-            if (ti <= si) {
-#pragma unroll
-                for (int ks = 0; ks < 4; ++ks) { const bf16x8 af = *(const LAS bf16x8*)(lds + L_KB + (si * 16 + fr) * 272 + ks * 64 + fq * 16), bfv = *(const LAS bf16x8*)(lds + L_QB + (ti * 16 + fr) * 272 + ks * 64 + fq * 16);
+            if (tix <= si) {
+#pragma unroll
+                for (int ks = 0; ks < 4; ++ks) { const bf16x8 af = *(const LAS bf16x8*)(lds + L_KB + (si * 16 + fr) * 272 + ks * 64 + fq * 16), bfv = *(const LAS bf16x8*)(lds + L_QB + (tix * 16 + fr) * 272 + ks * 64 + fq * 16);
                     a2 = __builtin_amdgcn_mfma_f32_16x16x32_bf16(af, bfv, a2, 0, 0, 0); }
             }
-            const int t = ti * 16 + fr, s0 = si * 16 + fq * 4;
+            const int t = tix * 16 + fr, s0 = si * 16 + fq * 4;
             const float p0 = (t >= s0) ? a1[0] : a2[0], p1 = (t >= s0 + 1) ? a1[1] : a2[1], p2 = (t >= s0 + 2) ? a1[2] : a2[2], p3 = (t >= s0 + 3) ? a1[3] : a2[3];
             u32x2 o; o.x = cvt_pk_bf16(p0, p1); o.y = cvt_pk_bf16(p2, p3);
             *(LAS u32x2*)(lds + L_P + t * 144 + s0 * 2) = o;
         }
+        bf16_t* gp = GA + (size_t)row0 * 1024 + h * 256 + nq * 64; const unsigned goff = (unsigned)((2 * tp * 16 + fr) * 1024 + fq * 4) * 2u;
+        u32x2 gwv[2][4];
+#pragma unroll
+        for (int x = 0; x < 2; ++x)
+#pragma unroll
+            for (int nt = 0; nt < 4; ++nt) gwv[x][nt] = gldo<u32x2>(gp + (size_t)x * 16 * 1024 + nt * 16, goff);
         __syncthreads();
-        const int ti = wv & 3, nh = wv >> 2;
-        f32x4 acc[8];
-#pragma unroll
-        for (int i = 0; i < 8; ++i) acc[i] = (f32x4){0.f, 0.f, 0.f, 0.f};
-        bf16x8 bP[2], bQ[4];
-#pragma unroll
-        for (int ks = 0; ks < 2; ++ks) bP[ks] = *(const LAS bf16x8*)(lds + L_P + (ti * 16 + fr) * 144 + ks * 64 + fq * 16);
-#pragma unroll
-        for (int ks = 0; ks < 4; ++ks) bQ[ks] = *(const LAS bf16x8*)(lds + L_QA + (ti * 16 + fr) * 272 + ks * 64 + fq * 16);
-        const unsigned char* sp = US + (size_t)(c > 0 ? slot - 1 : slot) * 65536;
-#pragma unroll
-        for (int nt = 0; nt < 8; ++nt) {
-            const int n = (nh * 8 + nt) * 16 + fr;
-#pragma unroll
-            for (int ks = 0; ks < 2; ++ks) { const bf16x8 af = *(const LAS bf16x8*)(lds + L_VT3 + n * 144 + ks * 64 + fq * 16); acc[nt] = __builtin_amdgcn_mfma_f32_16x16x32_bf16(af, bP[ks], acc[nt], 0, 0, 0); }
-            if (c > 0) {
-#pragma unroll
-                for (int ks = 0; ks < 4; ++ks) { const bf16x8 af = gld<bf16x8>(sp + n * 256 + ks * 64 + fq * 16); acc[nt] = __builtin_amdgcn_mfma_f32_16x16x32_bf16(af, bQ[ks], acc[nt], 0, 0, 0); }
+        f32x4 acc[2][4];
+#pragma unroll
+        for (int x = 0; x < 2; ++x)
+#pragma unroll
+            for (int i = 0; i < 4; ++i) acc[x][i] = (f32x4){0.f, 0.f, 0.f, 0.f};
+        bf16x8 bP[2][2], bQ[2][4];
+#pragma unroll
+        for (int x = 0; x < 2; ++x) {
+#pragma unroll
+            for (int ks = 0; ks < 2; ++ks) bP[x][ks] = *(const LAS bf16x8*)(lds + L_P + ((2 * tp + x) * 16 + fr) * 144 + ks * 64 + fq * 16);
+#pragma unroll
+            for (int ks = 0; ks < 4; ++ks) bQ[x][ks] = *(const LAS bf16x8*)(lds + L_QA + ((2 * tp + x) * 16 + fr) * 272 + ks * 64 + fq * 16);
+        }
+#pragma unroll
+        for (int nt = 0; nt < 4; ++nt) {
+            const int n = (nq * 4 + nt) * 16 + fr;
+#pragma unroll
+            for (int ks = 0; ks < 2; ++ks) { const bf16x8 af = *(const LAS bf16x8*)(lds + L_VT3 + n * 144 + ks * 64 + fq * 16);
+#pragma unroll
+                for (int x = 0; x < 2; ++x) acc[x][nt] = __builtin_amdgcn_mfma_f32_16x16x32_bf16(af, bP[x][ks], acc[x][nt], 0, 0, 0); }
+        }
+        if (c > 0) {
+#pragma unroll
+            for (int nt = 0; nt < 4; ++nt)
+#pragma unroll
+                for (int ks = 0; ks < 4; ++ks)
+#pragma unroll
+                    for (int x = 0; x < 2; ++x) acc[x][nt] = __builtin_amdgcn_mfma_f32_16x16x32_bf16(sf[nt][ks], bQ[x][ks], acc[x][nt], 0, 0, 0);
+        }
+        LAS float* RS = (LAS float*)(lds + L_RS);
+#pragma unroll
+        for (int x = 0; x < 2; ++x) {
+            float ss = 0.f;
+#pragma unroll
+            for (int nt = 0; nt < 4; ++nt) ss += (acc[x][nt][0] * acc[x][nt][0] + acc[x][nt][1] * acc[x][nt][1]) + (acc[x][nt][2] * acc[x][nt][2] + acc[x][nt][3] * acc[x][nt][3]);
+            ss += __shfl_xor(ss, 16); ss += __shfl_xor(ss, 32);
+            if (fq == 0) RS[((2 * tp + x) * 16 + fr) * 4 + nq] = ss;
+        }
+        __syncthreads();
+#pragma unroll
+        for (int x = 0; x < 2; ++x) {
+            const f32x4 r4 = *(const LAS f32x4*)(RS + ((2 * tp + x) * 16 + fr) * 4);
+            const float rinv = 1.0f / sqrtf(((r4[0] + r4[1]) + (r4[2] + r4[3])) * (1.0f / 256.0f) + LN_EPS);
+#pragma unroll
+            for (int nt = 0; nt < 4; ++nt) {
+                const f32x4 gn = gldo<f32x4>(gnorm + h * 256 + nq * 64 + nt * 16, (unsigned)(fq * 4) * 4u);
+                const u32x2 gw = gwv[x][nt];
+                const float y0 = acc[x][nt][0] * rinv * gn[0] * siluf_(bf_lo(gw.x)), y1 = acc[x][nt][1] * rinv * gn[1] * siluf_(bf_hi(gw.x));
+                const float y2 = acc[x][nt][2] * rinv * gn[2] * siluf_(bf_lo(gw.y)), y3 = acc[x][nt][3] * rinv * gn[3] * siluf_(bf_hi(gw.y));
+                u32x2 o; o.x = cvt_pk_bf16(y0, y1); o.y = cvt_pk_bf16(y2, y3);
+                if (!dry) gsto<u32x2>(gp + (size_t)x * 16 * 1024 + nt * 16, goff, o);
             }
         }
-        float ss = 0.f;
-#pragma unroll
-        for (int nt = 0; nt < 8; ++nt) ss += (acc[nt][0] * acc[nt][0] + acc[nt][1] * acc[nt][1]) + (acc[nt][2] * acc[nt][2] + acc[nt][3] * acc[nt][3]);
-        ss += __shfl_xor(ss, 16); ss += __shfl_xor(ss, 32);
-        LAS float* RS = (LAS float*)(lds + L_RS);
-        const int t = ti * 16 + fr;
-        if (fq == 0) RS[t * 2 + nh] = ss;
-        __syncthreads();
-        const float rinv = 1.0f / sqrtf((RS[t * 2] + RS[t * 2 + 1]) * (1.0f / 256.0f) + LN_EPS);
-        bf16_t* gp = GA + (size_t)(row0 + t) * 1024 + h * 256;
-#pragma unroll
-        for (int nt = 0; nt < 8; ++nt) {
-            const int n0 = (nh * 8 + nt) * 16 + fq * 4;
-            const f32x4 gn = gld<f32x4>(gnorm + h * 256 + n0);
-            const u32x2 gw = gld<u32x2>(gp + n0);
-            const float y0 = acc[nt][0] * rinv * gn[0] * siluf_(bf_lo(gw.x)), y1 = acc[nt][1] * rinv * gn[1] * siluf_(bf_hi(gw.x));
-            const float y2 = acc[nt][2] * rinv * gn[2] * siluf_(bf_lo(gw.y)), y3 = acc[nt][3] * rinv * gn[3] * siluf_(bf_hi(gw.y));
-            u32x2 o; o.x = cvt_pk_bf16(y0, y1); o.y = cvt_pk_bf16(y2, y3);
-            gst<u32x2>(gp + n0, o);
-        }
-    }
-}
-
+    }
+}
 
 #define XB_TMO      128
 #define XB_XCNT(j)  (256  + 64 * (j))
@@ -676,7 +732,7 @@
 
 constexpr int PH_PER_LAYER = 10, N_PHASES = 1 + DEPTH * PH_PER_LAYER;
 
-__device__ __forceinline__ void run_phase(const Args& a, const Ctx& cx, LAS unsigned char* lds, int ph) {
+__device__ __forceinline__ void run_phase(CArgs& a, const Ctx& cx, LAS unsigned char* lds, int ph, bool dry) {
     unsigned char* ws = a.ws;
     if (ph == 0) {
         convert_weights(a, cx, lds, 0);
@@ -698,12 +754,12 @@
     case 1: pool_phase(cx, (const bf16_t*)(ws + WS_PIN), (bf16_t*)(ws + WS_F1)); break;
     case 2: {
         S.A0 = (const char*)(ws + WS_F1); S.B0 = (const char*)(ws + WS_WG); S.a_pm = (size_t)256 * 1024 * 2; S.a_pn = 256 * 2; S.b_pn = (size_t)65536 * 2; S.nN = 4; S.nwg = S.nM * S.nN;
-        pg8::EpiPool E{(bf16_t*)(ws + WS_GB), a.in[6] + (size_t)l * 1024};
+        pg8::EpiPool E{(bf16_t*)(ws + WS_GB), a.in[6] + (size_t)l * 1024, dry};
         pg8::gemm_phase<pg8::EpiPool>(lds, cx.tid, pg8::Gemm{1024, 256, 256}, S, E);
     } break;
     case 3: gla_p1(a, cx, lds, l); break;
-    case 4: gla_p2(a, cx); break;
-    case 5: gla_p3(a, cx, lds, l); break;
+    case 4: gla_p2(a, cx, dry); break;
+    case 5: gla_p3(a, cx, lds, l, dry); break;
     case 6: {
         S.A0 = (const char*)(ws + WS_X); S.B0 = (const char*)(ws + WS_WM); S.a_pm = (size_t)256 * 1024 * 2; S.b_pn = (size_t)256 * 1024 * 2; S.nN = 8; S.nwg = S.nM * S.nN;
         pg8::EpiSig E{(bf16_t*)(ws + WS_MG), a.in[7] + (size_t)l * 2048};
@@ -717,14 +773,14 @@
     } break;
     case 8: {
         S.A0 = (const char*)(ws + WS_PIN); S.B0 = (const char*)(ws + WS_WO); S.a_pm = (size_t)256 * 1024 * 2; S.b_pn = (size_t)256 * 1024 * 2; S.nN = 4; S.nwg = S.nM * S.nN;
-        pg8::EpiOut E{l == 0 ? a.in[0] : a.out, a.out};
+        pg8::EpiOut E{l == 0 ? a.in[0] : a.out, a.out, dry};
         pg8::gemm_phase<pg8::EpiOut>(lds, cx.tid, pg8::Gemm{1024, 1024, 1024}, S, E);
     } break;
     default: {
         const bool more = (l + 1 < DEPTH);
         if (more) { convert_weights(a, cx, lds, l + 1); __syncthreads(); }
         row_phase(cx, lds, a.out, a.out, more ? (bf16_t*)(ws + WS_X) : nullptr, more ? (float*)(ws + WS_AL) : nullptr,
-                  a.in[1] + (size_t)(more ? l + 1 : l) * 1024 * INC + 3072, a.in[11] + (size_t)l * 1024, a.in[12] + (size_t)l * 1024, true);
+                  a.in[1] + (size_t)(more ? l + 1 : l) * 1024 * INC + 3072, a.in[11] + (size_t)l * 1024, a.in[12] + (size_t)l * 1024, true, dry);
     } break;
     }
 }
@@ -740,15 +796,12 @@
     for (int idx = a.ph_lo; idx < a.ph_hi; ++idx) {
         if (idx > a.ph_lo) { if (a.ph_lo < 0) grid.sync();
             for (int r = 0; r < SYNC_REPS; ++r) xcd_barrier(bar); }
-        int ph = 0;
-        if (idx > 0) { const int l = (idx - 1) / PPL, e = (idx - 1) % PPL; const int sp = (DUP_SP >= 0 && e > DUP_SP) ? e - 1 : e; ph = 1 + l * PH_PER_LAYER + sp; }
+        int ph = 0; bool dry = false;
+        if (idx > 0) { const int l = (idx - 1) / PPL, e = (idx - 1) % PPL; const int sp = (DUP_SP >= 0 && e > DUP_SP) ? e - 1 : e; ph = 1 + l * PH_PER_LAYER + sp; dry = (DUP_SP >= 0 && e == DUP_SP); }
         int tid = threadIdx.x; asm volatile("" : "+v"(tid));
         Ctx cx; cx.tid = tid; cx.lane = tid & 63; cx.wave = __builtin_amdgcn_readfirstlane(tid >> 6); cx.G = gridDim.x; cx.bid = blockIdx.x;
-        Args b = a;
-#pragma unroll
-        for (int i = 0; i < 13; ++i) asm volatile("" : "+s"(b.in[i]));
-        asm volatile("" : "+s"(b.out)); asm volatile("" : "+s"(b.ws));
-        run_phase(b, cx, lds, ph);
+        CArgs* kp = (CArgs*)__builtin_amdgcn_kernarg_segment_ptr(); asm volatile("" : "+s"(kp));
+        run_phase(*kp, cx, lds, ph, dry);
     }
 }
 
```
